# Kernel tuning notes

Measured on AMD Instinct MI355X. Metric: run time of the kernel, lower is better.

## Reference

```python
"""Hybrid decoder trunk: 2 layers of a macaron block with parallel head groups.

Per layer (pre-RMSNorm everywhere, plain residual adds):
  x += 1/2 * SwiGLU_1(RMSNorm(x))                         (macaron half-step FFN)
  h  = RMSNorm(x); P = h @ w_in                            (one combined input projection)
       P columns -> [q | k | v | forget logits | GLU value | GLU gate]
       group A: forgetting attention (FoX), 8 heads x 64, causal, swept in 128-query blocks
       group B: Conformer conv module, 512 channels: GLU -> causal depthwise conv (31)
                -> LayerNorm over channels -> swish
  x += concat(RMSNorm_A(attn), RMSNorm_B(conv)) @ w_out   (one output projection)
  x += CrossAttn(RMSNorm(x), RMSNorm(mem))                 (4 heads into 256 memory tokens)
  x += 1/2 * SwiGLU_2(RMSNorm(x))                          (macaron half-step FFN)
final RMSNorm.

Inputs:  x (BATCH, SEQ, D_MODEL) f32, mem (BATCH, 256, D_MODEL) f32, per-layer params stacked on a
         leading DEPTH axis.
Output:  (BATCH, SEQ, D_MODEL).
"""
import math
import jax, jax.numpy as jnp
from jax import lax

D_MODEL = 1024
BATCH = 8
SEQ = 2048
DEPTH = 2

N_MEM = 256
D_MIX = D_MODEL
D_ATTN = D_MIX // 2
D_CONV = D_MIX - D_ATTN
HEAD_DIM = 64
N_ATTN_HEADS = D_ATTN // HEAD_DIM
CONV_WIDTH = 31
Q_BLOCK = 128
N_XATTN_HEADS = 4
XATTN_HEAD_DIM = D_MODEL // N_XATTN_HEADS
D_FF = 2816
D_IN = 3 * D_ATTN + N_ATTN_HEADS + 2 * D_CONV
EPS = 1e-6
NEG_INF = -1e30


def rmsnorm(x, g):
    xf = x.astype(jnp.float32)
    y = xf * lax.rsqrt(jnp.mean(xf * xf, axis=-1, keepdims=True) + EPS)
    return (y * g.astype(jnp.float32)).astype(x.dtype)


def layernorm(x, g, b):
    xf = x.astype(jnp.float32)
    mu = jnp.mean(xf, axis=-1, keepdims=True)
    xc = xf - mu
    y = xc * lax.rsqrt(jnp.mean(xc * xc, axis=-1, keepdims=True) + EPS)
    return (y * g.astype(jnp.float32) + b.astype(jnp.float32)).astype(x.dtype)


def swiglu(h, w_gate, w_up, w_down):
    return (jax.nn.silu(h @ w_gate) * (h @ w_up)) @ w_down


def fox_attention(q, k, v, logf):
    """Forgetting attention. q,k,v: (B,S,H,Dh); logf: (B,S,H) float32 log forget gates.
    logit[t,s] = q_t.k_s / sqrt(Dh) + (c_t - c_s), c = cumsum(log f), s <= t."""
    B, S, H, Dh = q.shape
    scale = 1.0 / math.sqrt(Dh)
    c = jnp.transpose(jnp.cumsum(logf, axis=1), (0, 2, 1))
    outs = []
    for i in range(S // Q_BLOCK):
        q0, q1 = i * Q_BLOCK, (i + 1) * Q_BLOCK
        qb = q[:, q0:q1]
        kb = k[:, :q1]
        vb = v[:, :q1]
        s = jnp.einsum('bqhd,bkhd->bhqk', qb, kb).astype(jnp.float32) * scale
        s = s + c[:, :, q0:q1, None] - c[:, :, None, :q1]
        mask = (q0 + jnp.arange(Q_BLOCK))[:, None] >= jnp.arange(q1)[None, :]
        s = jnp.where(mask[None, None], s, NEG_INF)
        p = jax.nn.softmax(s, axis=-1).astype(v.dtype)
        outs.append(jnp.einsum('bhqk,bkhd->bqhd', p, vb))
    return jnp.concatenate(outs, axis=1)


def causal_depthwise_conv(u, w, b):
    """u: (B,S,C); w: (K,C); b: (C,). Left-padded so position t reads t-K+1..t."""
    C = u.shape[-1]
    kern = w.astype(u.dtype)[:, None, :]
    y = lax.conv_general_dilated(
        u, kern, window_strides=(1,), padding=[(CONV_WIDTH - 1, 0)],
        dimension_numbers=('NWC', 'WIO', 'NWC'), feature_group_count=C)
    return y + b.astype(u.dtype)


def hybrid_mix(h, w_in, b_f, conv_w, conv_b, ln_g, ln_b, attn_g, conv_g, w_out):
    B, S, _ = h.shape
    proj = h @ w_in
    splits = [D_ATTN, 2 * D_ATTN, 3 * D_ATTN, 3 * D_ATTN + N_ATTN_HEADS,
              3 * D_ATTN + N_ATTN_HEADS + D_CONV]
    q, k, v, f_logit, a, g = jnp.split(proj, splits, axis=-1)
    q = q.reshape(B, S, N_ATTN_HEADS, HEAD_DIM)
    k = k.reshape(B, S, N_ATTN_HEADS, HEAD_DIM)
    v = v.reshape(B, S, N_ATTN_HEADS, HEAD_DIM)
    logf = jax.nn.log_sigmoid((f_logit + b_f).astype(jnp.float32))
    attn = fox_attention(q, k, v, logf).reshape(B, S, D_ATTN)
    u = a * jax.nn.sigmoid(g)
    u = causal_depthwise_conv(u, conv_w, conv_b)
    u = jax.nn.silu(layernorm(u, ln_g, ln_b))
    y = jnp.concatenate([rmsnorm(attn, attn_g), rmsnorm(u, conv_g)], axis=-1)
    return y @ w_out


def memory_cross_attention(h, mem_n, w_q, w_kv, w_o):
    B, S, _ = h.shape
    q = (h @ w_q).reshape(B, S, N_XATTN_HEADS, XATTN_HEAD_DIM)
    kv = mem_n @ w_kv
    k, v = jnp.split(kv, 2, axis=-1)
    k = k.reshape(B, -1, N_XATTN_HEADS, XATTN_HEAD_DIM)
    v = v.reshape(B, -1, N_XATTN_HEADS, XATTN_HEAD_DIM)
    s = jnp.einsum('bqhd,bmhd->bhqm', q, k).astype(jnp.float32) / math.sqrt(XATTN_HEAD_DIM)
    p = jax.nn.softmax(s, axis=-1).astype(v.dtype)
    o = jnp.einsum('bhqm,bmhd->bqhd', p, v).reshape(B, S, D_MODEL)
    return o @ w_o


def setup_inputs(seed: int = 0) -> dict:
    key = jax.random.key(seed)
    ks = iter(jax.random.split(key, 32))
    L = DEPTH

    def w(shape, fan_in):
        return jax.random.normal(next(ks), shape, jnp.float32) * (fan_in ** -0.5)

    def gain(shape):
        return 1.0 + 0.02 * jax.random.normal(next(ks), shape, jnp.float32)

    def bias(shape):
        return 0.02 * jax.random.normal(next(ks), shape, jnp.float32)

    return {
        "x": jax.random.normal(next(ks), (BATCH, SEQ, D_MODEL), jnp.float32),
        "mem": jax.random.normal(next(ks), (BATCH, N_MEM, D_MODEL), jnp.float32),
        "ffn1_norm_g": gain((L, D_MODEL)),
        "ffn1_w_gate": w((L, D_MODEL, D_FF), D_MODEL),
        "ffn1_w_up": w((L, D_MODEL, D_FF), D_MODEL),
        "ffn1_w_down": w((L, D_FF, D_MODEL), D_FF),
        "mix_norm_g": gain((L, D_MODEL)),
        "w_in": w((L, D_MODEL, D_IN), D_MODEL),
        "b_f": jax.random.uniform(next(ks), (L, N_ATTN_HEADS), jnp.float32, 1.0, 6.0),
        "conv_w": w((L, CONV_WIDTH, D_CONV), CONV_WIDTH),
        "conv_b": bias((L, D_CONV)),
        "conv_ln_g": gain((L, D_CONV)),
        "conv_ln_b": bias((L, D_CONV)),
        "attn_out_g": gain((L, D_ATTN)),
        "conv_out_g": gain((L, D_CONV)),
        "w_out": w((L, D_MIX, D_MODEL), D_MIX),
        "xattn_norm_g": gain((L, D_MODEL)),
        "mem_norm_g": gain((L, D_MODEL)),
        "xattn_w_q": w((L, D_MODEL, D_MODEL), D_MODEL),
        "xattn_w_kv": w((L, D_MODEL, 2 * D_MODEL), D_MODEL),
        "xattn_w_o": w((L, D_MODEL, D_MODEL), D_MODEL),
        "ffn2_norm_g": gain((L, D_MODEL)),
        "ffn2_w_gate": w((L, D_MODEL, D_FF), D_MODEL),
        "ffn2_w_up": w((L, D_MODEL, D_FF), D_MODEL),
        "ffn2_w_down": w((L, D_FF, D_MODEL), D_FF),
        "final_norm_g": gain((D_MODEL,)),
    }


def reference(x, mem, ffn1_norm_g, ffn1_w_gate, ffn1_w_up, ffn1_w_down, mix_norm_g, w_in, b_f,
              conv_w, conv_b, conv_ln_g, conv_ln_b, attn_out_g, conv_out_g, w_out,
              xattn_norm_g, mem_norm_g, xattn_w_q, xattn_w_kv, xattn_w_o,
              ffn2_norm_g, ffn2_w_gate, ffn2_w_up, ffn2_w_down, final_norm_g):
    for l in range(DEPTH):
        x = x + 0.5 * swiglu(rmsnorm(x, ffn1_norm_g[l]), ffn1_w_gate[l], ffn1_w_up[l], ffn1_w_down[l])
        x = x + hybrid_mix(rmsnorm(x, mix_norm_g[l]), w_in[l], b_f[l], conv_w[l], conv_b[l],
                           conv_ln_g[l], conv_ln_b[l], attn_out_g[l], conv_out_g[l], w_out[l])
        x = x + memory_cross_attention(rmsnorm(x, xattn_norm_g[l]), rmsnorm(mem, mem_norm_g[l]),
                                       xattn_w_q[l], xattn_w_kv[l], xattn_w_o[l])
        x = x + 0.5 * swiglu(rmsnorm(x, ffn2_norm_g[l]), ffn2_w_gate[l], ffn2_w_up[l], ffn2_w_down[l])
    return rmsnorm(x, final_norm_g)
```

## Files before the change

### kernel.hip

```cpp
#include <hip/hip_runtime.h>
#include <cstdio>
#include <cstdint>
template <int X> __device__ __forceinline__ float swz_xor(float v) { return __int_as_float(__builtin_amdgcn_ds_swizzle(__float_as_int(v), (X << 10) | 0x1f)); }
__device__ __forceinline__ float sum_x32(float v) { auto rr = __builtin_amdgcn_permlane32_swap(__float_as_uint(v), __float_as_uint(v), false, false); return __uint_as_float(rr[0]) + __uint_as_float(rr[1]); }
__device__ __forceinline__ float max_x32(float v) { auto rr = __builtin_amdgcn_permlane32_swap(__float_as_uint(v), __float_as_uint(v), false, false); return fmaxf(__uint_as_float(rr[0]), __uint_as_float(rr[1])); }
__device__ __forceinline__ float wave_sum64(float v) { v += swz_xor<1>(v); v += swz_xor<2>(v); v += swz_xor<4>(v); v += swz_xor<8>(v); v += swz_xor<16>(v); return sum_x32(v); }
namespace pg8 {
#define PG8_LAS __attribute__((address_space(3)))
typedef unsigned short bf16_t;
typedef short bf16x8 __attribute__((ext_vector_type(8)));
typedef float f32x4 __attribute__((ext_vector_type(4)));
typedef float f32x2 __attribute__((ext_vector_type(2)));
typedef unsigned u32x4 __attribute__((ext_vector_type(4)));
constexpr int BM = 256, BK = 64, HALF = 128, HTB = HALF * BK * 2  , STAGE_BYTES = 8 * HTB, NXCD = 8, WGM = 8;

__host__ __device__ __forceinline__ int lds_byte(int r, int c) { const int st = (r >> 4) * 2 + (c >> 5), rr = r & 15, cc = c & 31, ob = rr * 64 + cc * 2; return st * 1024 + (ob ^ (((ob >> 9) & 1) << 5)); }
__host__ __device__ __forceinline__ void stage_rc(int b, int& R, int& C) { const int st = b / 1024, sb = b % 1024, swz = sb ^ (((sb >> 9) & 1) << 5); R = (st >> 1) * 16 + swz / 64; C = (st & 1) * 32 + (swz % 64) / 2; }
__host__ __device__ __forceinline__ int perm32(int rho) { const int n = rho >> 4, i = rho & 15; return 8 * (i >> 2) + 4 * n + (i & 3); }

struct Unit { int pm, pn; const char* a; const char* b; int aux; };
template <int LDA, int LDB, int K_> struct Gemm { static constexpr int lda = LDA, ldb = LDB, K = K_; };

__device__ __forceinline__ unsigned cvt_pk_bf16(float lo, float hi) { unsigned r; asm volatile("v_cvt_pk_bf16_f32 %0, %1, %2" : "=v"(r) : "v"(lo), "v"(hi)); return r; }


template <class Epi, class Sched, class Gemm, bool ALIGN_EPI = true, bool SP2 = true>
__device__ __forceinline__ void gemm_phase(PG8_LAS unsigned char* lds, const Gemm g, const Sched& S, const Epi& E, const int tid) {
    const int wid = __builtin_amdgcn_readfirstlane(tid >> 6), lane = tid & 63, wr = wid >> 2, wc = wid & 3, fr = lane & 15, fq = lane >> 4;
    constexpr int K = Gemm::K, nt = K / BK;
    unsigned voffA[2], voffB[2];
#pragma unroll
    for (int i = 0; i < 2; ++i) { int R, C; stage_rc(tid * 16 + i * 8192, R, C); const int Rb = Epi::PERM ? ((R & ~31) + perm32(R & 31)) : R;
        voffA[i] = (unsigned)(R * Gemm::lda + C) * 2u; voffB[i] = (unsigned)(Rb * Gemm::ldb + C) * 2u; }
    constexpr size_t kstep = (size_t)(BK * 2);
    constexpr size_t hstepA = (size_t)HALF * Gemm::lda * 2, hstepB = (size_t)HALF * Gemm::ldb * 2;
    const unsigned ldsw = (unsigned)wid * 1024u;
    const int aoff = lds_byte(wr * 64 + fr, fq * 8), boff = lds_byte(wc * 32 + fr, fq * 8);
#define PG8_SA(b, h) (((b) * 2 + (h)) * HTB)
#define PG8_SB(b, h) ((4 + (b) * 2 + (h)) * HTB)
#define PG8_STAGE(bufoff, gbase, voff) do { _Pragma("unroll") for (int _i = 0; _i < 2; ++_i) \
        __builtin_amdgcn_global_load_lds((const unsigned*)((const char*)(gbase) + (voff)[_i]), (PG8_LAS unsigned*)(lds + (bufoff) + ldsw + _i * 8192), 16, 0, 0); } while (0)
#define PG8_LDA(dst, b, h) do { _Pragma("unroll") for (int m = 0; m < 4; ++m) _Pragma("unroll") for (int k = 0; k < 2; ++k) dst[m][k] = *(const PG8_LAS bf16x8*)(lds + PG8_SA(b, h) + aoff + m * 2048 + k * 1024); } while (0)
#define PG8_LDB(dst, b, h) do { _Pragma("unroll") for (int n = 0; n < 2; ++n) _Pragma("unroll") for (int k = 0; k < 2; ++k) dst[n][k] = *(const PG8_LAS bf16x8*)(lds + PG8_SB(b, h) + boff + n * 2048 + k * 1024); } while (0)
#define PG8_MMA(ai, bj, At, Bt) do { __builtin_amdgcn_s_setprio(1); _Pragma("unroll") for (int m = 0; m < 4; ++m) _Pragma("unroll") for (int n = 0; n < 2; ++n) _Pragma("unroll") for (int k = 0; k < 2; ++k) \
        acc[ai][bj][m][n] = __builtin_amdgcn_mfma_f32_16x16x32_bf16(Bt[n][k], At[m][k], acc[ai][bj][m][n], 0, 0, 0); __builtin_amdgcn_s_setprio(0); } while (0)
#define PG8_WAIT_V(n) asm volatile("s_waitcnt vmcnt(" #n ")" ::: "memory")
#define PG8_WAIT_L(n) asm volatile("s_waitcnt lgkmcnt(" #n ")" ::: "memory")
#define PG8_BAR __builtin_amdgcn_s_barrier()
#define PG8_SCHED __builtin_amdgcn_sched_barrier(0)
    Unit cur, nxt; int ui = 0;
    if (!S.next(0, cur)) return;
    f32x4 acc[2][2][4][2];
#pragma unroll
    for (int a = 0; a < 2; ++a)
#pragma unroll
        for (int b = 0; b < 2; ++b)
#pragma unroll
            for (int m = 0; m < 4; ++m)
#pragma unroll
                for (int n = 0; n < 2; ++n) acc[a][b][m][n] = (f32x4){0.f, 0.f, 0.f, 0.f};
    bf16x8 At[4][2], B0[2][2], B1[2][2];
    const char* cA = cur.a; const char* cB = cur.b;
    if constexpr (SP2) {
        PG8_STAGE(PG8_SB(0, 0), cB, voffB); PG8_STAGE(PG8_SB(0, 1), cB + hstepB, voffB); PG8_STAGE(PG8_SA(0, 0), cA, voffA); PG8_STAGE(PG8_SA(0, 1), cA + hstepA, voffA);
        if (wr == 1) PG8_BAR;
        PG8_WAIT_V(2); PG8_BAR;
        PG8_STAGE(PG8_SB(1, 0), cB + kstep, voffB); PG8_STAGE(PG8_SA(1, 0), cA + kstep, voffA); PG8_STAGE(PG8_SB(1, 1), cB + hstepB + kstep, voffB);
        PG8_WAIT_V(6); PG8_BAR;
    } else {
        PG8_STAGE(PG8_SB(0, 0), cB, voffB); PG8_STAGE(PG8_SA(0, 0), cA, voffA); PG8_STAGE(PG8_SB(0, 1), cB + hstepB, voffB); PG8_STAGE(PG8_SA(0, 1), cA + hstepA, voffA);
        if (wr == 1) PG8_BAR;
        PG8_WAIT_V(4); PG8_BAR;
        PG8_STAGE(PG8_SB(1, 0), cB + kstep, voffB); PG8_STAGE(PG8_SA(1, 0), cA + kstep, voffA); PG8_STAGE(PG8_SB(1, 1), cB + hstepB + kstep, voffB);
        PG8_WAIT_V(6); PG8_BAR;
    }
    for (;;) {
        const bool has_next = S.next(ui + 1, nxt);
        const char* nA = has_next ? nxt.a : cA; const char* nB = has_next ? nxt.b : cB;
#pragma unroll 1
        for (int t = 0; t < nt; t += 2) {
            const bool last = (t == nt - 2);
            const char* a1 = cA + (size_t)(t + 1) * kstep;
            const char* a2 = last ? nA : cA + (size_t)(t + 2) * kstep; const char* b2 = last ? nB : cB + (size_t)(t + 2) * kstep;
            const char* a3 = a2 + kstep; const char* b3 = b2 + kstep;
            if constexpr (Epi::MIDK > 0) { if (t == Epi::MIDK) E.midk(acc, cur, wr, wc, fr, fq); }
            if constexpr (SP2) {
            PG8_LDB(B0, 0, 0); PG8_LDB(B1, 0, 1); PG8_SCHED; PG8_LDA(At, 0, 0); PG8_STAGE(PG8_SA(1, 1), a1 + hstepA, voffA);
            PG8_WAIT_V(8); PG8_WAIT_L(0); PG8_BAR; PG8_MMA(0, 0, At, B0); PG8_MMA(0, 1, At, B1); PG8_BAR; PG8_SCHED;
            PG8_LDA(At, 0, 1); PG8_STAGE(PG8_SB(0, 0), b2, voffB); PG8_STAGE(PG8_SB(0, 1), b2 + hstepB, voffB); PG8_STAGE(PG8_SA(0, 0), a2, voffA);
            PG8_WAIT_V(8); PG8_WAIT_L(0); PG8_BAR; PG8_MMA(1, 0, At, B0); PG8_MMA(1, 1, At, B1); PG8_BAR; PG8_SCHED;
            PG8_LDB(B0, 1, 0); PG8_LDB(B1, 1, 1); PG8_SCHED; PG8_LDA(At, 1, 0); PG8_STAGE(PG8_SA(0, 1), a2 + hstepA, voffA);
            PG8_WAIT_V(8); PG8_WAIT_L(0); PG8_BAR; PG8_MMA(0, 0, At, B0); PG8_MMA(0, 1, At, B1); PG8_BAR; PG8_SCHED;
            PG8_LDA(At, 1, 1); PG8_STAGE(PG8_SB(1, 0), b3, voffB); PG8_STAGE(PG8_SB(1, 1), b3 + hstepB, voffB); PG8_STAGE(PG8_SA(1, 0), a3, voffA);
            PG8_WAIT_V(8); PG8_WAIT_L(0); PG8_BAR; PG8_MMA(1, 0, At, B0); PG8_MMA(1, 1, At, B1); PG8_BAR; PG8_SCHED;
            } else {
            PG8_LDB(B0, 0, 0); PG8_SCHED; PG8_LDA(At, 0, 0); PG8_STAGE(PG8_SA(1, 1), a1 + hstepA, voffA);
            PG8_WAIT_L(8); PG8_BAR; PG8_WAIT_L(0); PG8_MMA(0, 0, At, B0); PG8_BAR; PG8_SCHED;
            PG8_LDB(B1, 0, 1); PG8_STAGE(PG8_SB(0, 0), b2, voffB);
            PG8_BAR; PG8_WAIT_L(0); PG8_MMA(0, 1, At, B1); PG8_BAR;
            PG8_LDA(At, 0, 1); PG8_STAGE(PG8_SA(0, 0), a2, voffA);
            PG8_BAR; PG8_WAIT_L(0); PG8_MMA(1, 0, At, B0); PG8_BAR; PG8_SCHED;
            PG8_STAGE(PG8_SB(0, 1), b2 + hstepB, voffB);
            PG8_WAIT_V(6); PG8_BAR; PG8_MMA(1, 1, At, B1); PG8_BAR;
            PG8_LDB(B0, 1, 0); PG8_SCHED; PG8_LDA(At, 1, 0); PG8_STAGE(PG8_SA(0, 1), a2 + hstepA, voffA);
            PG8_WAIT_L(8); PG8_BAR; PG8_WAIT_L(0); PG8_MMA(0, 0, At, B0); PG8_BAR; PG8_SCHED;
            PG8_LDB(B1, 1, 1); PG8_STAGE(PG8_SB(1, 0), b3, voffB);
            PG8_BAR; PG8_WAIT_L(0); PG8_MMA(0, 1, At, B1); PG8_BAR;
            PG8_LDA(At, 1, 1); PG8_STAGE(PG8_SA(1, 0), a3, voffA);
            PG8_BAR; PG8_WAIT_L(0); PG8_MMA(1, 0, At, B0); PG8_BAR; PG8_SCHED;
            PG8_STAGE(PG8_SB(1, 1), b3 + hstepB, voffB);
            PG8_WAIT_V(6); PG8_BAR; PG8_MMA(1, 1, At, B1); PG8_BAR;
            }
        }
        if constexpr (ALIGN_EPI) { if (wr == 0) PG8_BAR; }
        E(acc, cur, wr, wc, fr, fq);
        if (!has_next) break;
#pragma unroll
        for (int a = 0; a < 2; ++a)
#pragma unroll
            for (int b = 0; b < 2; ++b)
#pragma unroll
                for (int m = 0; m < 4; ++m)
#pragma unroll
                    for (int n = 0; n < 2; ++n) acc[a][b][m][n] = (f32x4){0.f, 0.f, 0.f, 0.f};
        cur = nxt; cA = nA; cB = nB; ++ui;
        if constexpr (ALIGN_EPI) { if (wr == 1) PG8_BAR; }
    }
    PG8_WAIT_V(0);
    if constexpr (!ALIGN_EPI) { if (wr == 0) PG8_BAR; }
    PG8_BAR;
#undef PG8_SA
#undef PG8_SB
#undef PG8_STAGE
#undef PG8_LDA
#undef PG8_LDB
#undef PG8_MMA
#undef PG8_WAIT_V
#undef PG8_WAIT_L
#undef PG8_BAR
#undef PG8_SCHED
}
}
namespace pg8 {
constexpr float LOG2E = 1.4426950408889634f;
constexpr float RMS_EPS = 1e-6f;

template <int kind, int nM, int nN, size_t sA, size_t sB, size_t batchB = 0>
struct SchedT {
    static constexpr int nwg = nM * nN, G = 256;
    int c; const char* A; const char* B;
    __device__ __forceinline__ void init(int c_, const void* A_, const void* B_) { c = c_; A = (const char*)A_; B = (const char*)B_; }
    __device__ __forceinline__ bool next(int i, Unit& u) const {
        const int L = i * G + c; if (L >= nwg) return false;
        if constexpr (kind <= 1) {
            int wgid = L; { constexpr int q = nwg / NXCD, r = nwg % NXCD; const int xcd = wgid % NXCD, off = wgid / NXCD; wgid = (xcd < r ? xcd * (q + 1) : r * (q + 1) + (xcd - r) * q) + off; }
            constexpr int nig = WGM * nN; const int gid = wgid / nig, fm = gid * WGM, gsz = (nM - fm) < WGM ? (nM - fm) : WGM;
            u.pm = fm + ((wgid % nig) % gsz); u.pn = (wgid % nig) / gsz;
            u.a = A + (size_t)u.pm * sA; u.b = B + (size_t)u.pn * sB + (kind == 1 ? (size_t)(u.pm >> 3) * batchB : (size_t)0); u.aux = 0;
        } else if constexpr (kind == 2) {
            const int b_ = L >> 4, h = (L >> 2) & 3, t4 = L & 3;
            u.pm = b_ * 4 + h; u.pn = t4;
            u.a = A + ((size_t)b_ * 256 * 2048 + (size_t)h * 256) * 2; u.b = B + ((size_t)t4 * 256 * 1024 + (size_t)h * 256) * 2;
            u.aux = b_ * 1048576 + (h * 256) * 1024 + t4 * 256;
        } else {
            const int b_ = L >> 4, h = (L >> 2) & 3, t4 = L & 3;
            u.pm = t4; u.pn = b_ * 4 + h;
            u.a = A + ((size_t)t4 * 256 * 1024 + (size_t)h * 256) * 2; u.b = B + ((size_t)b_ * 256 * 2048 + 1024 + (size_t)h * 256) * 2;
            u.aux = b_ * 1048576 + (t4 * 256) * 1024 + h * 256;
        }
        return true;
    }
};

__device__ __forceinline__ void store8(bf16_t* p, const f32x4 v0, const f32x4 v1) {
    u32x4 w; w.x = cvt_pk_bf16(v0[0], v0[1]); w.y = cvt_pk_bf16(v0[2], v0[3]); w.z = cvt_pk_bf16(v1[0], v1[1]); w.w = cvt_pk_bf16(v1[2], v1[3]); *(u32x4*)p = w;
}
__device__ __forceinline__ float sigmoidf_fast(float z) { return __builtin_amdgcn_rcpf(1.0f + __builtin_amdgcn_exp2f(-z * LOG2E)); }
__device__ __forceinline__ f32x4 sig4(f32x4 z) { f32x4 r; r[0] = sigmoidf_fast(z[0]); r[1] = sigmoidf_fast(z[1]); r[2] = sigmoidf_fast(z[2]); r[3] = sigmoidf_fast(z[3]); return r; }

struct EpiSwiGLU {
    static constexpr bool PERM = true; static constexpr int MIDK = 0;
    bf16_t* H; const float* ss; static constexpr int ldh = 2816;
    __device__ __forceinline__ void midk(f32x4 (&)[2][2][4][2], const Unit&, int, int, int, int) const {}
    __device__ __forceinline__ void operator()(f32x4 (&acc)[2][2][4][2], const Unit& u, int wr, int wc, int fr, int fq) const {
        const int row0 = u.pm * BM + wr * 64 + fr, col0 = u.pn * HALF + wc * 32 + 8 * fq;
#pragma unroll
        for (int ai = 0; ai < 2; ++ai)
#pragma unroll
            for (int m = 0; m < 4; ++m) {
                const int row = row0 + ai * HALF + m * 16;
                const float rs = __builtin_amdgcn_rsqf(ss[row] * (1.0f / 1024.0f) + RMS_EPS);
                const f32x4 g0 = acc[ai][0][m][0] * rs, g1 = acc[ai][0][m][1] * rs, u0 = acc[ai][1][m][0] * rs, u1 = acc[ai][1][m][1] * rs;
                store8(H + (size_t)row * ldh + col0, g0 * sig4(g0) * u0, g1 * sig4(g1) * u1);
            }
    }
};

template <int MIDK_>
struct EpiResid {
    static constexpr bool PERM = true; static constexpr int MIDK = MIDK_;
    const float* xin; float* xout; bf16_t* xb; float* ssn; const float* ssa; float alpha;
    __device__ __forceinline__ void midk(f32x4 (&acc)[2][2][4][2], const Unit& u, int wr, int wc, int fr, int fq) const {
        const int row0 = u.pm * BM + wr * 64 + fr;
#pragma unroll
        for (int ai = 0; ai < 2; ++ai)
#pragma unroll
            for (int m = 0; m < 4; ++m) {
                const float rs = __builtin_amdgcn_rsqf(ssa[row0 + ai * HALF + m * 16] * (1.0f / 512.0f) + RMS_EPS);
#pragma unroll
                for (int bj = 0; bj < 2; ++bj)
#pragma unroll
                    for (int n = 0; n < 2; ++n) acc[ai][bj][m][n] *= rs;
            }
    }
    __device__ __forceinline__ void operator()(f32x4 (&acc)[2][2][4][2], const Unit& u, int wr, int wc, int fr, int fq) const {
        const int row0 = u.pm * BM + wr * 64 + fr, col0 = u.pn * BM + wc * 32 + 8 * fq;
#pragma unroll
        for (int ai = 0; ai < 2; ++ai)
#pragma unroll
            for (int m = 0; m < 4; ++m) {
                const int row = row0 + ai * HALF + m * 16; float q = 0.f;
#pragma unroll
                for (int bj = 0; bj < 2; ++bj) {
                    const size_t off = (size_t)row * 1024 + col0 + bj * HALF;
                    const f32x4 r0 = *(const f32x4*)(xin + off), r1 = *(const f32x4*)(xin + off + 4);
                    const f32x4 v0 = r0 + acc[ai][bj][m][0] * alpha, v1 = r1 + acc[ai][bj][m][1] * alpha;
                    *(f32x4*)(xout + off) = v0; *(f32x4*)(xout + off + 4) = v1;
                    store8(xb + off, v0, v1);
                    q += (v0[0] * v0[0] + v0[1] * v0[1]) + (v0[2] * v0[2] + v0[3] * v0[3]) + (v1[0] * v1[0] + v1[1] * v1[1]) + (v1[2] * v1[2] + v1[3] * v1[3]);
                }
                q += swz_xor<16>(q); q = sum_x32(q);
                if (fq == 0) atomicAdd(ssn + row, q);
            }
    }
};

struct EpiWin {
    static constexpr bool PERM = true; static constexpr int MIDK = 0;
    bf16_t *Y, *KB, *VB, *UB; float* LOGFT; const float* ss; const float* bfp; float qscale;
    __device__ __forceinline__ void midk(f32x4 (&)[2][2][4][2], const Unit&, int, int, int, int) const {}
    __device__ __forceinline__ void operator()(f32x4 (&acc)[2][2][4][2], const Unit& u, int wr, int wc, int fr, int fq) const {
        const int row0 = u.pm * BM + wr * 64 + fr, cw = wc * 32 + 8 * fq; const int pn = u.pn;
#pragma unroll
        for (int ai = 0; ai < 2; ++ai)
#pragma unroll
            for (int m = 0; m < 4; ++m) {
                const int row = row0 + ai * HALF + m * 16;
                const float rs = __builtin_amdgcn_rsqf(ss[row] * (1.0f / 1024.0f) + RMS_EPS);
                if (pn < 6) {
                    bf16_t* base; int ld; float sc = rs;
                    if (pn < 2) { base = Y + pn * BM; ld = 1024; sc = rs * qscale; } else if (pn < 4) { base = KB + (pn - 2) * BM; ld = 512; } else { base = VB + (pn - 4) * BM; ld = 512; }
#pragma unroll
                    for (int bj = 0; bj < 2; ++bj) store8(base + (size_t)row * ld + bj * HALF + cw, acc[ai][bj][m][0] * sc, acc[ai][bj][m][1] * sc);
                } else if (pn < 10) {
                    const f32x4 a0 = acc[ai][0][m][0] * rs, a1 = acc[ai][0][m][1] * rs, g0 = acc[ai][1][m][0] * rs, g1 = acc[ai][1][m][1] * rs;
                    store8(UB + (size_t)row * 512 + (pn - 6) * HALF + cw, a0 * sig4(g0), a1 * sig4(g1));
                } else {
                    if (wc == 0 && fq == 0) {
                        const int b = row >> 11, t = row & 2047;
#pragma unroll
                        for (int n = 0; n < 2; ++n)
#pragma unroll
                            for (int e = 0; e < 4; ++e) {
                                const int h = 4 * n + e; const float z = acc[ai][0][m][n][e] * rs + bfp[h];
                                LOGFT[(size_t)(b * 8 + h) * 2048 + t] = fminf(z, 0.f) - log1pf(expf(-fabsf(z)));
                            }
                    }
                }
            }
    }
};

struct EpiRowScale {
    static constexpr bool PERM = true; static constexpr int MIDK = 0;
    bf16_t* O; const float* ssr; float scale; static constexpr int ldc = 2048;
    __device__ __forceinline__ void midk(f32x4 (&)[2][2][4][2], const Unit&, int, int, int, int) const {}
    __device__ __forceinline__ void operator()(f32x4 (&acc)[2][2][4][2], const Unit& u, int wr, int wc, int fr, int fq) const {
        const int row0 = u.pm * BM + wr * 64 + fr, col0 = u.pn * BM + wc * 32 + 8 * fq;
#pragma unroll
        for (int ai = 0; ai < 2; ++ai)
#pragma unroll
            for (int m = 0; m < 4; ++m) {
                const int row = row0 + ai * HALF + m * 16;
                const float rs = (ssr ? __builtin_amdgcn_rsqf(ssr[row] * (1.0f / 1024.0f) + RMS_EPS) : 1.0f) * scale;
#pragma unroll
                for (int bj = 0; bj < 2; ++bj) store8(O + (size_t)row * ldc + col0 + bj * HALF, acc[ai][bj][m][0] * rs, acc[ai][bj][m][1] * rs);
            }
    }
};

struct EpiAux {
    static constexpr bool PERM = true; static constexpr int MIDK = 0;
    bf16_t* O; float scale; static constexpr int ldc = 1024;
    __device__ __forceinline__ void midk(f32x4 (&)[2][2][4][2], const Unit&, int, int, int, int) const {}
    __device__ __forceinline__ void operator()(f32x4 (&acc)[2][2][4][2], const Unit& u, int wr, int wc, int fr, int fq) const {
        bf16_t* base = O + u.aux + (size_t)(wr * 64 + fr) * ldc + wc * 32 + 8 * fq;
#pragma unroll
        for (int ai = 0; ai < 2; ++ai)
#pragma unroll
            for (int m = 0; m < 4; ++m)
#pragma unroll
                for (int bj = 0; bj < 2; ++bj) store8(base + (size_t)(ai * HALF + m * 16) * ldc + bj * HALF, acc[ai][bj][m][0] * scale, acc[ai][bj][m][1] * scale);
    }
};

struct EpiSoftmax {
    static constexpr bool PERM = true; static constexpr int MIDK = 0;
    bf16_t* XP; const float* ss; PG8_LAS float* scr;
    __device__ __forceinline__ void midk(f32x4 (&)[2][2][4][2], const Unit&, int, int, int, int) const {}
    __device__ __forceinline__ void operator()(f32x4 (&acc)[2][2][4][2], const Unit& u, int wr, int wc, int fr, int fq) const {
        const int row0 = u.pm * BM + wr * 64 + fr, col0 = u.pn * BM + wc * 32 + 8 * fq;
        PG8_LAS float* TM = scr; PG8_LAS float* TS = scr + 1024;
        float rs[2][4];
#pragma unroll
        for (int ai = 0; ai < 2; ++ai)
#pragma unroll
            for (int m = 0; m < 4; ++m) {
                const int rl = ai * HALF + wr * 64 + m * 16 + fr;
                rs[ai][m] = __builtin_amdgcn_rsqf(ss[u.pm * BM + rl] * (1.0f / 1024.0f) + RMS_EPS);
                float v = -3.0e38f;
#pragma unroll
                for (int bj = 0; bj < 2; ++bj)
#pragma unroll
                    for (int n = 0; n < 2; ++n) { const f32x4 x = acc[ai][bj][m][n]; v = fmaxf(v, fmaxf(fmaxf(x[0], x[1]), fmaxf(x[2], x[3]))); }
                v = fmaxf(v, swz_xor<16>(v)); v = max_x32(v);
                if (fq == 0) TM[rl * 4 + wc] = v * rs[ai][m];
            }
        asm volatile("s_waitcnt lgkmcnt(0)" ::: "memory"); __builtin_amdgcn_s_barrier(); asm volatile("" ::: "memory");
#pragma unroll
        for (int ai = 0; ai < 2; ++ai)
#pragma unroll
            for (int m = 0; m < 4; ++m) {
                const int rl = ai * HALF + wr * 64 + m * 16 + fr;
                const f32x4 t = *(const PG8_LAS f32x4*)(TM + rl * 4);
                const float mrow = fmaxf(fmaxf(t[0], t[1]), fmaxf(t[2], t[3]));
                float s = 0.f;
#pragma unroll
                for (int bj = 0; bj < 2; ++bj)
#pragma unroll
                    for (int n = 0; n < 2; ++n) { f32x4 x = acc[ai][bj][m][n] * rs[ai][m] - mrow;
                        x[0] = __builtin_amdgcn_exp2f(x[0]); x[1] = __builtin_amdgcn_exp2f(x[1]); x[2] = __builtin_amdgcn_exp2f(x[2]); x[3] = __builtin_amdgcn_exp2f(x[3]);
                        acc[ai][bj][m][n] = x; s += (x[0] + x[1]) + (x[2] + x[3]); }
                s += swz_xor<16>(s); s = sum_x32(s);
                if (fq == 0) TS[rl * 4 + wc] = s;
            }
        asm volatile("s_waitcnt lgkmcnt(0)" ::: "memory"); __builtin_amdgcn_s_barrier(); asm volatile("" ::: "memory");
#pragma unroll
        for (int ai = 0; ai < 2; ++ai)
#pragma unroll
            for (int m = 0; m < 4; ++m) {
                const int rl = ai * HALF + wr * 64 + m * 16 + fr;
                const f32x4 t = *(const PG8_LAS f32x4*)(TS + rl * 4);
                const float inv = __builtin_amdgcn_rcpf((t[0] + t[1]) + (t[2] + t[3]));
#pragma unroll
                for (int bj = 0; bj < 2; ++bj) store8(XP + (size_t)(u.pm * BM + rl) * 1024 + col0 + bj * HALF, acc[ai][bj][m][0] * inv, acc[ai][bj][m][1] * inv);
            }
    }
};
}
#include <hip/hip_bf16.h>
namespace attn_body {
using bf16=__hip_bfloat16;
using bf16x8=__attribute__((ext_vector_type(8)))short;
using s16x4=__attribute__((ext_vector_type(4)))short;
using f32x16=__attribute__((ext_vector_type(16)))float;
using f32x4_t=__attribute__((ext_vector_type(4)))float;
using u32x4=__attribute__((ext_vector_type(4)))unsigned;
#define ATT_LAS __attribute__((address_space(3)))
constexpr int BATCH=8,NHEAD=8,SEQ=2048,D=64,QP=1024,KP=512;
constexpr int NW=8,QBLK=32,QB=QBLK*NW,KVBLK=64,NQB=SEQ/QB;
__device__ __forceinline__ int crow(int r,int hi){return (r&3)+8*(r>>2)+4*hi;}
#define SBAR() __builtin_amdgcn_sched_barrier(0)
__device__ __forceinline__ void cmask(f32x16&p0,f32x16&p1,int jb,int qrel,int hi){
  const float NEG=-INFINITY; int kb=64*jb+4*hi;
  #pragma unroll
  for(int r=0;r<16;++r){int kv=kb+(r&3)+8*(r>>2); if(kv>qrel)p0[r]=NEG; if(kv+32>qrel)p1[r]=NEG;}
}
constexpr int NSLOT=3, SLOTB=8192;
constexpr int LDS_K=0, LDS_V=NSLOT*SLOTB, LDS_WS=2*NSLOT*SLOTB, LDS_OST=LDS_WS+NW*64*4, LDS_CB=LDS_OST+NW*4096  , LDS_WT=LDS_CB+SEQ*4, LDS_BYTES=LDS_WT+64;
__device__ __forceinline__ void glds16(const void*gsrc,unsigned lds_dst){unsigned keep;
  asm volatile("s_mov_b32 %0, m0\n\ts_mov_b32 m0, %2\n\ts_nop 0\n\tglobal_load_lds_dwordx4 %1, off\n\ts_mov_b32 m0, %0":"=&s"(keep):"v"(gsrc),"s"(lds_dst):"memory");}
__device__ __forceinline__ float max3f(float a,float b,float c){float r;asm("v_max3_f32 %0, %1, %2, %3":"=v"(r):"v"(a),"v"(b),"v"(c));return r;}
__device__ __forceinline__ float max2f(float a,float b){float r;asm("v_max_f32_e32 %0, %1, %2":"=v"(r):"v"(a),"v"(b));return r;}
__device__ __forceinline__ float fadd_s(float a,float b){float r;asm("v_add_f32_e32 %0, %1, %2":"=v"(r):"v"(a),"v"(b));return r;}
__device__ __forceinline__ float fsub_s(float a,float b){float r;asm("v_sub_f32_e32 %0, %1, %2":"=v"(r):"v"(a),"v"(b));return r;}
typedef float f32x2_t __attribute__((ext_vector_type(2))); typedef __bf16 bf16x2_t __attribute__((ext_vector_type(2)));
__device__ __forceinline__ unsigned cvtpk_s(float lo,float hi){f32x2_t v={lo,hi};bf16x2_t b=__builtin_convertvector(v,bf16x2_t);return __builtin_bit_cast(unsigned,b);}
#define WAIT_BAR(N) asm volatile("s_waitcnt vmcnt(" #N ") lgkmcnt(0)\n\ts_barrier":::"memory")

__device__ __forceinline__ void qkt(f32x16&p0,f32x16&p1,const char*Kslot,const bf16x8*qr,const f32x16&negm,int r32,int hi){
  const char*kb=Kslot+hi*1024+r32*16;
  #pragma unroll
  for(int d0=0;d0<4;++d0){
    const bf16x8 b0=*reinterpret_cast<const bf16x8*>(kb+d0*2048);
    const bf16x8 b1=*reinterpret_cast<const bf16x8*>(kb+d0*2048+512);
    if(d0==0){p0=__builtin_amdgcn_mfma_f32_32x32x16_bf16(b0,qr[0],negm,0,0,0);p1=__builtin_amdgcn_mfma_f32_32x32x16_bf16(b1,qr[0],negm,0,0,0);}
    else{p0=__builtin_amdgcn_mfma_f32_32x32x16_bf16(b0,qr[d0],p0,0,0,0);p1=__builtin_amdgcn_mfma_f32_32x32x16_bf16(b1,qr[d0],p1,0,0,0);}}
}
typedef ATT_LAS const char* lds_cptr;
typedef short v4i16_t __attribute__((ext_vector_type(4)));
__device__ __forceinline__ void kload8(bf16x8*kf,lds_cptr kp){
  kf[0]=*(const ATT_LAS bf16x8*)(kp);      kf[1]=*(const ATT_LAS bf16x8*)(kp+512);
  kf[2]=*(const ATT_LAS bf16x8*)(kp+2048); kf[3]=*(const ATT_LAS bf16x8*)(kp+2560);
  kf[4]=*(const ATT_LAS bf16x8*)(kp+4096); kf[5]=*(const ATT_LAS bf16x8*)(kp+4608);
  kf[6]=*(const ATT_LAS bf16x8*)(kp+6144); kf[7]=*(const ATT_LAS bf16x8*)(kp+6656);
}
__device__ __forceinline__ void kload2(bf16x8*kf,lds_cptr kp,int j){ kf[2*j]=*(const ATT_LAS bf16x8*)(kp+j*2048); kf[2*j+1]=*(const ATT_LAS bf16x8*)(kp+j*2048+512); }
__device__ __forceinline__ s16x4 vtr(lds_cptr p){ return __builtin_bit_cast(s16x4,__builtin_amdgcn_ds_read_tr16_b64_v4i16((ATT_LAS v4i16_t*)p)); }
__device__ __forceinline__ float rowmax(const f32x16&p0,const f32x16&p1){
  float a=max3f(p0[0],p0[1],p1[0]),b=max3f(p0[2],p0[3],p1[1]);a=max3f(a,p1[2],p1[3]);
  #pragma unroll
  for(int r=4;r<16;r+=4){a=max3f(a,p0[r],p0[r+1]);b=max3f(b,p0[r+2],p0[r+3]);a=max3f(a,p1[r],p1[r+1]);b=max3f(b,p1[r+2],p1[r+3]);}
  const float m=max2f(a,b);
  auto rr=__builtin_amdgcn_permlane32_swap(__float_as_uint(m),__float_as_uint(m),false,false);
  return max2f(__uint_as_float(rr[0]),__uint_as_float(rr[1]));
}
__device__ __forceinline__ void pv(f32x16*o,int vb,bf16x8 pa0,bf16x8 pa1,bf16x8 pa2,bf16x8 pa3){
  #pragma unroll
  for(int d0=0;d0<2;++d0){s16x4 lo[4],hi[4];
    #pragma unroll
    for(int ks=0;ks<4;++ks){
      asm volatile("ds_read_b64_tr_b16 %0,%1 offset:%c2":"=&v"(lo[ks]):"v"(vb),"i"(d0*4096+ks*1024):"memory");
      asm volatile("ds_read_b64_tr_b16 %0,%1 offset:%c2":"=&v"(hi[ks]):"v"(vb),"i"(d0*4096+ks*1024+512):"memory");}
    asm volatile("s_waitcnt lgkmcnt(0)":::"memory");SBAR();
    #define PK(k) (bf16x8){lo[k][0],lo[k][1],lo[k][2],lo[k][3],hi[k][0],hi[k][1],hi[k][2],hi[k][3]}
    o[d0]=__builtin_amdgcn_mfma_f32_32x32x16_bf16(pa0,PK(0),o[d0],0,0,0);
    o[d0]=__builtin_amdgcn_mfma_f32_32x32x16_bf16(pa1,PK(1),o[d0],0,0,0);
    o[d0]=__builtin_amdgcn_mfma_f32_32x32x16_bf16(pa2,PK(2),o[d0],0,0,0);
    o[d0]=__builtin_amdgcn_mfma_f32_32x32x16_bf16(pa3,PK(3),o[d0],0,0,0);
    #undef PK
  }
}
__device__ __forceinline__ void scan_bias(const float*LOGFT,int bh,char*shm,const int tid){
  const int lane=tid&63,wid=tid>>6;
  ATT_LAS float*cb=(ATT_LAS float*)(shm+LDS_CB); ATT_LAS float*wt=(ATT_LAS float*)(shm+LDS_WT);
  const f32x4_t v=*(const f32x4_t*)(LOGFT+(size_t)bh*SEQ+4*tid);
  const float s0=v[0],s1=s0+v[1],s2=s1+v[2],s3=s2+v[3];
  float incl=s3;
  #pragma unroll
  for(int o=1;o<64;o<<=1){const float n=__int_as_float(__builtin_amdgcn_ds_bpermute((lane-o)<<2,__float_as_int(incl))); if(lane>=o)incl+=n;}
  if(lane==63)wt[wid]=incl;
  asm volatile("s_waitcnt lgkmcnt(0)\n\ts_barrier":::"memory");
  float woff=0.f;
  #pragma unroll
  for(int w=0;w<8;++w){const float x=wt[w]; if(w<wid)woff+=x;}
  const float ex=woff+incl-s3; const float L2E=-1.4426950408889634f;
  f32x4_t o4; o4[0]=(ex+s0)*L2E;o4[1]=(ex+s1)*L2E;o4[2]=(ex+s2)*L2E;o4[3]=(ex+s3)*L2E;
  *(ATT_LAS f32x4_t*)(cb+4*tid)=o4;
  asm volatile("s_waitcnt lgkmcnt(0)\n\ts_barrier":::"memory");
}
template<int THRL> __device__ __forceinline__ void attn_unit(int b,int h,int qb,const bf16*Q,const bf16*K,const bf16*V,bf16*O,float*ssa,char*shm,const int tid){
  const int lane=tid&63,r32=lane&31,hi=lane>>5; const int wid=__builtin_amdgcn_readfirstlane(tid>>6);
  const long rowbase=(long)b*SEQ; const int q0=qb*QB;
  const bf16*Qw=Q+(rowbase+q0+wid*QBLK)*QP+h*D;
  const bf16*Kh=K+rowbase*KP+h*D,*Vh=V+rowbase*KP+h*D;
  const unsigned lds0=(unsigned)(uintptr_t)shm;
  float*wsf=(float*)(shm+LDS_WS)+wid*64;
  const ATT_LAS float*cbh=(const ATT_LAS float*)(shm+LDS_CB)+4*hi;
  const bf16*ksrc=Kh+(long)lane*KP+wid*8;
  const bf16*vsrc=Vh+(long)(16*(wid&3)+(lane>>2))*KP+(wid>>2)*32+(lane&3)*8;
  const unsigned kdst=lds0+LDS_K+wid*1024, vdst=lds0+LDS_V+wid*1024;
  #define DMA_K(t,slot) glds16(ksrc+(long)(t)*KVBLK*KP,(unsigned)__builtin_amdgcn_readfirstlane(kdst+(slot)))
  #define DMA_V(t,slot) glds16(vsrc+(long)(t)*KVBLK*KP,(unsigned)__builtin_amdgcn_readfirstlane(vdst+(slot)))
  const int vb0=(int)(lds0+LDS_V)+((lane>>4)&1)*32+(lane&3)*8+(4*hi+((lane&15)>>2))*64;
  const char*Kbase=shm+LDS_K; bf16x8 kf[8];
  const lds_cptr shm3=(lds_cptr)shm; const lds_cptr kp0=shm3+LDS_K+hi*1024+r32*16; const lds_cptr vp0=shm3+LDS_V+((lane>>4)&1)*32+(lane&3)*8+(4*hi+((lane&15)>>2))*64;
  const int NT=(q0+QB)/KVBLK;
  DMA_K(0,0);DMA_V(0,0);DMA_K(1,SLOTB);
  bf16x8 qr[4];
  #pragma unroll
  for(int d0=0;d0<4;++d0)qr[d0]=*reinterpret_cast<const bf16x8*>(&Qw[(long)r32*QP+d0*16+hi*8]);
  float mhat=0.f,l_reg=0.f;f32x16 o[2];o[0]=f32x16{};o[1]=f32x16{};f32x16 negm=f32x16{};asm volatile("":"+v"(negm));
  const int qrel=wid*QBLK+r32;
  #define CMASK(P0,P1,t) do{int jb_=(t)-(NT-4); if(jb_>=0)cmask(P0,P1,jb_,qrel,hi);}while(0)
  #define ADDB(P0,P1,t) do{ const ATT_LAS float*cbt_=cbh+64*(t); \
    _Pragma("unroll") for(int j_=0;j_<4;++j_){ const f32x4_t b0_=*(const ATT_LAS f32x4_t*)(cbt_+8*j_), b1_=*(const ATT_LAS f32x4_t*)(cbt_+32+8*j_); \
      _Pragma("unroll") for(int i_=0;i_<4;++i_){P0[4*j_+i_]+=b0_[i_];P1[4*j_+i_]+=b1_[i_];} } }while(0)
  bool resc=false;
  #define START(P0,P1) do{ const float rm=rowmax(P0,P1); resc=false; \
    { const float dl=rm; mhat=fadd_s(mhat,dl); \
      _Pragma("unroll") for(int r=0;r<16;++r){P0[r]=fsub_s(P0[r],dl);P1[r]=fsub_s(P1[r],dl);} \
      _Pragma("unroll") for(int r=0;r<16;++r)negm[r]=-mhat; asm volatile("":"+v"(negm)); } \
    _Pragma("unroll") for(int r=0;r<16;++r)P0[r]=__builtin_amdgcn_exp2f(P0[r]); }while(0)
  #define RESC() do{ if(resc){ asm volatile("s_waitcnt lgkmcnt(0)":::"memory"); \
      _Pragma("unroll") for(int d_=0;d_<2;++d_) _Pragma("unroll") for(int r=0;r<16;++r)o[d_][r]*=wsf[crow(r,hi)]; } }while(0)
  f32x16 pA0,pA1,pB0,pB1;
  int sl_prev=0,sl_cur=0,sl_next=SLOTB;
  #define ROT() do{sl_prev=sl_cur;sl_cur=sl_next;sl_next=(sl_next==(NSLOT-1)*SLOTB)?0:sl_next+SLOTB;}while(0)
  DMA_K(2,2*SLOTB);
  WAIT_BAR(3);
  qkt(pA0,pA1,Kbase,qr,negm,r32,hi);asm volatile("s_nop 15\n\ts_nop 7":"+v"(pA0),"+v"(pA1));ADDB(pA0,pA1,0);asm volatile("s_nop 3":"+v"(pA0),"+v"(pA1));CMASK(pA0,pA1,0);
  START(pA0,pA1);
  _Pragma("unroll") for(int r=0;r<16;++r)pA1[r]=__builtin_amdgcn_exp2f(pA1[r]);
  WAIT_BAR(0);
  DMA_K(3,0);DMA_V(1,SLOTB);
  ROT();
  kload8(kf,kp0+sl_cur);
  WAIT_BAR(2);
  s16x4 vlo[8],vhi[8]; u32x4 pw0,pw1,pw2,pw3;
  #define PKW(P,B) cvtpk_s(P[B],P[B+1])
  #define PAF(k) __builtin_bit_cast(bf16x8,pw##k)
  #define VFR(i) (bf16x8){vlo[i][0],vlo[i][1],vlo[i][2],vlo[i][3],vhi[i][0],vhi[i][1],vhi[i][2],vhi[i][3]}
  #define PIN(x) asm volatile("":"+v"(x))
  #define MX3(a,b,c) __builtin_fmaxf(__builtin_fmaxf((a),(b)),(c))
  #define GAPA(MF,A0,A1,A2,A3,W0,W1,PW) do{ MF; sacc+=A0; sacc+=A1; sacc+=A2; sacc+=A3; PIN(sacc); W0; W1; PIN(PW); SBAR(); }while(0)
  #define EX(v) __builtin_amdgcn_exp2f(v)
  #define GAPB(MF,X,B) do{ MF; X[B]=EX(X[B]); X[B+1]=EX(X[B+1]); X[B+2]=EX(X[B+2]); X[B+3]=EX(X[B+3]); PIN(X); SBAR(); }while(0)
  #define VRD(i) do{ vlo[i]=vtr(vp_+(((i)>>2)*4096+((i)&3)*1024)); vhi[i]=vtr(vp_+(((i)>>2)*4096+((i)&3)*1024+512)); }while(0)
  #define KRD(G,j) do{ if(G){ kload2(kf,kp0+sl_next,j); SBAR(); } }while(0)
  #define STEP(C0,C1,P0,P1,t,GK,GV,GL) do{ SBAR(); \
    const lds_cptr vp_=vp0+sl_prev; \
    VRD(0); SBAR(); float sacc=(P0[0]+P0[1]); \
    GAPA(C0=__builtin_amdgcn_mfma_f32_32x32x16_bf16(kf[0],qr[0],negm,0,0,0), P0[2],P0[3],P0[4],P0[5],     pw0[0]=PKW(P0,0), pw0[1]=PKW(P0,2), pw0); \
    VRD(4); SBAR(); GAPA(C1=__builtin_amdgcn_mfma_f32_32x32x16_bf16(kf[1],qr[0],negm,0,0,0), P0[6],P0[7],P0[8],P0[9],     pw0[2]=PKW(P0,4), pw0[3]=PKW(P0,6), pw0); \
    VRD(1); SBAR(); GAPA(C0=__builtin_amdgcn_mfma_f32_32x32x16_bf16(kf[2],qr[1],C0,0,0,0),   P0[10],P0[11],P0[12],P0[13], pw1[0]=PKW(P0,8), pw1[1]=PKW(P0,10), pw1); \
    VRD(5); SBAR(); GAPA(C1=__builtin_amdgcn_mfma_f32_32x32x16_bf16(kf[3],qr[1],C1,0,0,0),   P0[14],P0[15],P1[0],P1[1],   pw1[2]=PKW(P0,12),pw1[3]=PKW(P0,14), pw1); \
    VRD(2); SBAR(); GAPA(C0=__builtin_amdgcn_mfma_f32_32x32x16_bf16(kf[4],qr[2],C0,0,0,0),   P1[2],P1[3],P1[4],P1[5],     pw2[0]=PKW(P1,0), pw2[1]=PKW(P1,2), pw2); \
    VRD(6); SBAR(); GAPA(C1=__builtin_amdgcn_mfma_f32_32x32x16_bf16(kf[5],qr[2],C1,0,0,0),   P1[6],P1[7],P1[8],P1[9],     pw2[2]=PKW(P1,4), pw2[3]=PKW(P1,6), pw2); \
    VRD(3); SBAR(); GAPA(C0=__builtin_amdgcn_mfma_f32_32x32x16_bf16(kf[6],qr[3],C0,0,0,0),   P1[10],P1[11],P1[12],P1[13], pw3[0]=PKW(P1,8), pw3[1]=PKW(P1,10), pw3); \
    VRD(7); SBAR(); GAPA(C1=__builtin_amdgcn_mfma_f32_32x32x16_bf16(kf[7],qr[3],C1,0,0,0),   P1[14],P1[15],0.f,0.f,       pw3[2]=PKW(P1,12),pw3[3]=PKW(P1,14), pw3); \
    l_reg+=sacc; \
    if(GK){DMA_K((t)+3,sl_cur);} if(GV){DMA_V((t)+1,sl_next);} \
    ADDB(C0,C1,t); \
    CMASK(C0,C1,t); \
    { float a=MX3(C0[0],C0[1],C1[0]),b=MX3(C0[2],C0[3],C1[1]); a=MX3(a,C1[2],C1[3]); \
      _Pragma("unroll") for(int r=4;r<16;r+=4){a=MX3(a,C0[r],C0[r+1]);b=MX3(b,C0[r+2],C0[r+3]);a=MX3(a,C1[r],C1[r+1]);b=MX3(b,C1[r+2],C1[r+3]);} \
      float rm=__builtin_fmaxf(a,b); { auto rr=__builtin_amdgcn_permlane32_swap(__float_as_uint(rm),__float_as_uint(rm),false,false); rm=__builtin_fmaxf(__uint_as_float(rr[0]),__uint_as_float(rr[1])); } \
      resc=false; \
      if(__builtin_expect(__any(rm>(float)THRL),0)){ const float dl=__builtin_fmaxf(rm,0.f); mhat+=dl; \
        _Pragma("unroll") for(int r=0;r<16;++r){C0[r]-=dl;C1[r]-=dl;} \
        _Pragma("unroll") for(int r=0;r<16;++r)negm[r]=-mhat; asm volatile("":"+v"(negm)); \
        const float f=__builtin_amdgcn_exp2f(-dl); l_reg*=f; if(hi==0)wsf[r32]=f; resc=true; } } \
    SBAR(); \
    GAPB(o[0]=__builtin_amdgcn_mfma_f32_32x32x16_bf16(PAF(0),VFR(0),o[0],0,0,0), C0,0); \
    GAPB(o[1]=__builtin_amdgcn_mfma_f32_32x32x16_bf16(PAF(0),VFR(4),o[1],0,0,0), C0,4); \
    KRD(GL,0); GAPB(o[0]=__builtin_amdgcn_mfma_f32_32x32x16_bf16(PAF(1),VFR(1),o[0],0,0,0), C0,8); \
    KRD(GL,1); GAPB(o[1]=__builtin_amdgcn_mfma_f32_32x32x16_bf16(PAF(1),VFR(5),o[1],0,0,0), C0,12); \
    KRD(GL,2); GAPB(o[0]=__builtin_amdgcn_mfma_f32_32x32x16_bf16(PAF(2),VFR(2),o[0],0,0,0), C1,0); \
    KRD(GL,3); GAPB(o[1]=__builtin_amdgcn_mfma_f32_32x32x16_bf16(PAF(2),VFR(6),o[1],0,0,0), C1,4); \
    GAPB(o[0]=__builtin_amdgcn_mfma_f32_32x32x16_bf16(PAF(3),VFR(3),o[0],0,0,0), C1,8); \
    GAPB(o[1]=__builtin_amdgcn_mfma_f32_32x32x16_bf16(PAF(3),VFR(7),o[1],0,0,0), C1,12); \
    }while(0)
  int t=1;
  #undef CMASK
  #define CMASK(P0,P1,t) do{}while(0)
  for(;t+5<NT;t+=2){
    STEP(pB0,pB1,pA0,pA1,t,true,true,true);     WAIT_BAR(2); RESC(); ROT();
    STEP(pA0,pA1,pB0,pB1,t+1,true,true,true);   WAIT_BAR(2); RESC(); ROT();
  }
  #undef CMASK
  #define CMASK(P0,P1,t) do{int jb_=(t)-(NT-4); if(jb_>=0)cmask(P0,P1,jb_,qrel,hi);}while(0)
  #define ENDW(tt) do{ if((tt)+3<NT){WAIT_BAR(2);} else if((tt)+2<NT){WAIT_BAR(1);} else {WAIT_BAR(0);} }while(0)
  for(;t+1<NT;t+=2){
    STEP(pB0,pB1,pA0,pA1,t,(t+3<NT),(t+1<NT),(t+1<NT));       ENDW(t);   RESC(); ROT();
    STEP(pA0,pA1,pB0,pB1,t+1,(t+4<NT),(t+2<NT),(t+2<NT));     ENDW(t+1); RESC(); ROT();
  }
  STEP(pB0,pB1,pA0,pA1,NT-1,false,false,false); RESC();
  { float sacc=pB0[0]+pB0[1]; _Pragma("unroll") for(int r=2;r<16;++r)sacc+=pB0[r]; _Pragma("unroll") for(int r=0;r<16;++r)sacc+=pB1[r]; l_reg+=sacc;
    pw0=(u32x4){PKW(pB0,0),PKW(pB0,2),PKW(pB0,4),PKW(pB0,6)};pw1=(u32x4){PKW(pB0,8),PKW(pB0,10),PKW(pB0,12),PKW(pB0,14)};pw2=(u32x4){PKW(pB1,0),PKW(pB1,2),PKW(pB1,4),PKW(pB1,6)};pw3=(u32x4){PKW(pB1,8),PKW(pB1,10),PKW(pB1,12),PKW(pB1,14)};
    SBAR(); pv(o,vb0+sl_cur,PAF(0),PAF(1),PAF(2),PAF(3)); }
  #undef PKW
  #undef PAF
  #undef VFR
  #undef PIN
  #undef MX3
  #undef GAPA
  #undef GAPB
  #undef EX
  #undef VRD
  #undef KRD
  #undef STEP
  #undef ENDW
  {auto rr=__builtin_amdgcn_permlane32_swap(__float_as_uint(l_reg),__float_as_uint(l_reg),false,false);l_reg=__uint_as_float(rr[0])+__uint_as_float(rr[1]);}
  if(hi==0)wsf[32+r32]=l_reg;asm volatile("s_waitcnt lgkmcnt(0)":::"memory");
  float rli[16];
  #pragma unroll
  for(int r=0;r<16;++r)rli[r]=__builtin_amdgcn_rcpf(wsf[32+crow(r,hi)]);
  bf16*Ow=O+(rowbase+q0+wid*QBLK)*QP+h*D;
  float*ssw=ssa+rowbase+q0+wid*QBLK;
  { bf16*stg=(bf16*)(shm+LDS_OST)+wid*2048;
    #pragma unroll
    for(int r=0;r<16;++r){const int orow=crow(r,hi);
      #pragma unroll
      for(int d0=0;d0<2;++d0)stg[orow*64+d0*32+r32]=__float2bfloat16(o[d0][r]*rli[r]);}
    asm volatile("s_waitcnt lgkmcnt(0)":::"memory");
    #pragma unroll
    for(int i=0;i<4;++i){const int row=i*8+(lane>>3),ch=lane&7; const u32x4 v=*(const u32x4*)(stg+row*64+ch*8); *(u32x4*)(Ow+(long)row*QP+ch*8)=v;
      float q=0.f;
      #pragma unroll
      for(int e=0;e<4;++e){const float lo=__uint_as_float(v[e]<<16),hi2=__uint_as_float(v[e]&0xffff0000u); q+=lo*lo+hi2*hi2;}
      q+=swz_xor<1>(q);q+=swz_xor<2>(q);q+=swz_xor<4>(q);
      if(ch==0)atomicAdd(ssw+row,q);} }
  asm volatile("s_waitcnt lgkmcnt(0)\n\ts_barrier":::"memory");
  #undef DMA_K
  #undef DMA_V
  #undef CMASK
  #undef ADDB
  #undef START
  #undef RESC
  #undef ROT
}
#undef SBAR
#undef WAIT_BAR

constexpr int CONV_W=31, CONV_C=512, CONV_TOK=64, CONV_ROWS=CONV_TOK+CONV_W-1;
__device__ __forceinline__ float wsum64(float v){ return wave_sum64(v); }
__device__ __forceinline__ void conv_unit(int unit,const bf16*UB,const float*cw,const float*cbias,const float*lng,const float*lnb,bf16*Y,char*shm,const int tid){
  const int lane=tid&63,wid=tid>>6;
  const int b=unit>>5,t0=(unit&31)*CONV_TOK;
  ATT_LAS u32x4*L=(ATT_LAS u32x4*)shm;
  for(int idx=tid;idx<CONV_ROWS*64;idx+=512){
    const int row=idx>>6,ch=idx&63,t=t0-(CONV_W-1)+row;
    u32x4 v=(u32x4){0u,0u,0u,0u};
    if(t>=0)v=*(const u32x4*)(UB+((size_t)b*SEQ+t)*CONV_C+ch*8);
    L[idx]=v;
  }
  __syncthreads();
  float acc[8][8];
  { const f32x4_t b0=*(const f32x4_t*)(cbias+8*lane),b1=*(const f32x4_t*)(cbias+8*lane+4);
    #pragma unroll
    for(int tt=0;tt<8;++tt){acc[tt][0]=b0[0];acc[tt][1]=b0[1];acc[tt][2]=b0[2];acc[tt][3]=b0[3];acc[tt][4]=b1[0];acc[tt][5]=b1[1];acc[tt][6]=b1[2];acc[tt][7]=b1[3];} }
  #pragma unroll 1
  for(int j=0;j<CONV_W;++j){
    const f32x4_t w0=*(const f32x4_t*)(cw+j*CONV_C+8*lane),w1=*(const f32x4_t*)(cw+j*CONV_C+8*lane+4);
    #pragma unroll
    for(int tt=0;tt<8;++tt){
      const u32x4 u=L[(wid*8+tt+j)*64+lane];
      acc[tt][0]+=w0[0]*__uint_as_float(u[0]<<16); acc[tt][1]+=w0[1]*__uint_as_float(u[0]&0xffff0000u);
      acc[tt][2]+=w0[2]*__uint_as_float(u[1]<<16); acc[tt][3]+=w0[3]*__uint_as_float(u[1]&0xffff0000u);
      acc[tt][4]+=w1[0]*__uint_as_float(u[2]<<16); acc[tt][5]+=w1[1]*__uint_as_float(u[2]&0xffff0000u);
      acc[tt][6]+=w1[2]*__uint_as_float(u[3]<<16); acc[tt][7]+=w1[3]*__uint_as_float(u[3]&0xffff0000u);
    }
  }
  const f32x4_t g0=*(const f32x4_t*)(lng+8*lane),g1=*(const f32x4_t*)(lng+8*lane+4),e0=*(const f32x4_t*)(lnb+8*lane),e1=*(const f32x4_t*)(lnb+8*lane+4);
  const float gg[8]={g0[0],g0[1],g0[2],g0[3],g1[0],g1[1],g1[2],g1[3]},bb[8]={e0[0],e0[1],e0[2],e0[3],e1[0],e1[1],e1[2],e1[3]};
  #pragma unroll
  for(int tt=0;tt<8;++tt){
    float s=0.f;
    #pragma unroll
    for(int e=0;e<8;++e)s+=acc[tt][e];
    const float mu=wsum64(s)*(1.0f/CONV_C);
    float q=0.f;
    #pragma unroll
    for(int e=0;e<8;++e){acc[tt][e]-=mu;q+=acc[tt][e]*acc[tt][e];}
    const float rstd=__builtin_amdgcn_rsqf(wsum64(q)*(1.0f/CONV_C)+1e-6f);
    float q2=0.f;
    #pragma unroll
    for(int e=0;e<8;++e){float y=acc[tt][e]*rstd*gg[e]+bb[e]; y=y*__builtin_amdgcn_rcpf(1.0f+__builtin_amdgcn_exp2f(-y*1.4426950408889634f)); acc[tt][e]=y;q2+=y*y;}
    const float r2=__builtin_amdgcn_rsqf(wsum64(q2)*(1.0f/CONV_C)+1e-6f);
    u32x4 w;
    w[0]=cvtpk_s(acc[tt][0]*r2,acc[tt][1]*r2);w[1]=cvtpk_s(acc[tt][2]*r2,acc[tt][3]*r2);w[2]=cvtpk_s(acc[tt][4]*r2,acc[tt][5]*r2);w[3]=cvtpk_s(acc[tt][6]*r2,acc[tt][7]*r2);
    *(u32x4*)(Y+((size_t)b*SEQ+t0+wid*8+tt)*QP+CONV_C+8*lane)=w;
  }
  __syncthreads();
}
}
constexpr int NWAVES = 8;
constexpr int M = 16384, DM = 1024, DFF = 2816, SEQ = 2048, NBATCH = 8, NMEMROWS = 2048, NLAYER = 2;
constexpr size_t MiB = 1u << 20;
constexpr size_t WS_CTL = 0, CTL_ZERO_BYTES = 2 * MiB;
constexpr size_t WS_W = 2 * MiB;
constexpr size_t W_LAYER = 97 * MiB / 2;
constexpr size_t WO_1A = 0, WO_1B = 11 * MiB, WO_IN = WO_1B + 11 * MiB / 2, WO_OUT = WO_IN + 11 * MiB / 2, WO_XQ = WO_OUT + 2 * MiB, WO_XKV = WO_XQ + 2 * MiB, WO_XO = WO_XKV + 4 * MiB,
                 WO_2A = WO_XO + 2 * MiB, WO_2B = WO_2A + 11 * MiB;
static_assert(WO_2B + 11 * MiB / 2 == W_LAYER, "weight map");
constexpr size_t WS_XB = 100 * MiB;
constexpr size_t WS_MKV = 132 * MiB;
constexpr size_t WS_MEMB = 148 * MiB;
constexpr size_t WS_R1 = 152 * MiB;
constexpr size_t R1_H = 0;
constexpr size_t R1_Y = 0, R1_KB = 32 * MiB, R1_VB = 48 * MiB, R1_UB = 64 * MiB, R1_LOGF = 80 * MiB;
constexpr size_t R1_XP = 0, R1_WQK = 64 * MiB, R1_WVO = 80 * MiB;
constexpr size_t WS_END = 248 * MiB;
constexpr int CW_BAR = 4096;
constexpr size_t CTL_SS = 256 * 1024;
constexpr size_t CTL_SSA = CTL_SS + 9 * (size_t)M * 4, CTL_SSM = CTL_SSA + 2 * (size_t)M * 4;
static_assert(CTL_SSM + 2048 * 4 <= CTL_ZERO_BYTES, "ctl map");
constexpr int RING_OFF = 0, RING_BYTES = 131072;
constexpr int EPI_SCR_OFF = RING_BYTES;
constexpr int LDSCTL_OFF = RING_BYTES + 8192, MISC_OFF = LDSCTL_OFF + 320;
constexpr int LDS_BYTES = 147456;
static_assert(MISC_OFF + 128 <= LDS_BYTES, "LDS map");

#define GAS __attribute__((address_space(1)))
#define LAS __attribute__((address_space(3)))
typedef unsigned short bf16;
typedef unsigned v4u __attribute__((ext_vector_type(4)));
typedef float f32x4 __attribute__((ext_vector_type(4)));
typedef GAS unsigned gu32;
#define RLX_AGENT __ATOMIC_RELAXED, __HIP_MEMORY_SCOPE_AGENT
#define LDS_WAIT() asm volatile("s_waitcnt lgkmcnt(0)" ::: "memory")
__device__ __forceinline__ unsigned f2bf(float f) { unsigned u = __builtin_bit_cast(unsigned, f); return (u + 0x7fffu + ((u >> 16) & 1u)) >> 16; }
__device__ __forceinline__ unsigned pk2(float lo, float hi) { return f2bf(lo) | (f2bf(hi) << 16); }

#define XB_TMO      128
#define XB_XCNT(j)  (256  + 64 * (j))
#define XB_XSUB(j)  (1280 + 64 * (j))
#define XB_XGEN(j)  (2304 + 64 * (j))
#define XB_TOP      3328
#define XB_TOPGEN   3392
#define XCD_BAR_WORDS 3456
#define XB_SPIN_CAP (1u << 18)
__device__ __forceinline__ unsigned xb_ld(unsigned* p)              { return __hip_atomic_load(p, __ATOMIC_RELAXED, __HIP_MEMORY_SCOPE_AGENT); }
__device__ __forceinline__ unsigned xb_add(unsigned* p, unsigned v) { return __hip_atomic_fetch_add(p, v, __ATOMIC_RELAXED, __HIP_MEMORY_SCOPE_AGENT); }
__device__ __forceinline__ unsigned xb_xcc_id() { return (unsigned)__builtin_amdgcn_s_getreg((3 << 11) | 20) & 0xFu; }
#define XB_SPIN(cond, bar) do { unsigned _sp = 0; while (cond) { __builtin_amdgcn_s_sleep(1); \
    if ((++_sp & 255u) == 0u) { if (xb_ld(&(bar)[XB_TMO])) break; if (_sp > XB_SPIN_CAP) { atomicAdd(&(bar)[XB_TMO], 1u); break; } } } } while (0)
struct XcdBarrier { unsigned* bar; unsigned x; volatile LAS unsigned* st; };
__device__ __forceinline__ XcdBarrier xcd_barrier_post(unsigned* bar, volatile LAS unsigned* st) {
    XcdBarrier b; b.bar = bar; b.x = xb_xcc_id(); b.st = st;
    if (threadIdx.x == 0) (void)xb_add(&bar[XB_XCNT(b.x)], 1u);
    return b;
}
__device__ __forceinline__ void xcd_barrier_complete(unsigned* bar, unsigned x, unsigned& nloc, unsigned& nx) {
    const unsigned G = gridDim.x * gridDim.y * gridDim.z;
    unsigned sum, cnt, mine, sp = 0u;
    for (;;) {
        sum = 0u; cnt = 0u; mine = 0u;
#pragma unroll
        for (unsigned j = 0; j < 16; ++j) { const unsigned c = xb_ld(&bar[XB_XCNT(j)]); sum += c; cnt += (c > 0u) ? 1u : 0u; mine = (j == x) ? c : mine; }
        if (sum == G) break;
        __builtin_amdgcn_s_sleep(1);
        if ((++sp & 255u) == 0u) { if (xb_ld(&bar[XB_TMO])) break; if (sp > XB_SPIN_CAP) { atomicAdd(&bar[XB_TMO], 1u); break; } }
    }
    nloc = mine > 0u ? mine : 1u; nx = cnt > 0u ? cnt : 1u;
}
__device__ __forceinline__ void xcd_barrier(const XcdBarrier& b) {
    asm volatile("s_waitcnt vmcnt(0)" ::: "memory");
    __syncthreads();
    if (threadIdx.x == 0) {
        unsigned* bar = b.bar;
        __builtin_amdgcn_s_waitcnt(0);
        unsigned nloc = b.st[0], nx = b.st[1];
        if (nloc == 0u) { xcd_barrier_complete(bar, b.x, nloc, nx); b.st[0] = nloc; b.st[1] = nx; }
        const unsigned old = xb_add(&bar[XB_XSUB(b.x)], 1u);
        const unsigned gen = old / nloc;
        if (old + 1u == (gen + 1u) * nloc) {
            __builtin_amdgcn_fence(__ATOMIC_RELEASE, "agent");
            asm volatile("s_waitcnt vmcnt(0)" ::: "memory");
            const unsigned og = xb_add(&bar[XB_TOP], 1u);
            const unsigned tg = og / nx;
            if (og + 1u == (tg + 1u) * nx) xb_add(&bar[XB_TOPGEN], 1u);
            else XB_SPIN(xb_ld(&bar[XB_TOPGEN]) == tg, bar);
            __builtin_amdgcn_fence(__ATOMIC_ACQUIRE, "agent");
            xb_add(&bar[XB_XGEN(b.x)], 1u);
            asm volatile("s_waitcnt vmcnt(0)" ::: "memory");
        } else {
            XB_SPIN(xb_ld(&bar[XB_XGEN(b.x)]) == gen, bar);
            __builtin_amdgcn_fence(__ATOMIC_ACQUIRE, "agent");
            asm volatile("s_waitcnt vmcnt(0)" ::: "memory");
        }
    }
    __syncthreads();
}

__device__ __forceinline__ float wave_sum(float v) { return wave_sum64(v); }
__device__ __forceinline__ void tr_item(const float* W, int ldw, int col0, int nvalid, int k0, const float* gain, int gsplit, const float* gain2, bf16* WT, int ldt, int drow0, LAS float* scr, int lane) {
#pragma unroll 8
    for (int i = 0; i < 32; ++i) { const int kk = 2 * i + (lane >> 5), n = lane & 31, k = k0 + kk;
        float v = (n < nvalid) ? W[(size_t)k * ldw + col0 + n] : 0.f;
        if (gain) v *= (k < gsplit ? gain[k] : gain2[k - gsplit]);
        scr[kk * 33 + n] = v; }
    LDS_WAIT(); asm volatile("" ::: "memory");
    const int c = lane & 7;
#pragma unroll
    for (int j = 0; j < 4; ++j) { const int n = (lane >> 3) + 8 * j; const LAS float* s = scr + (8 * c) * 33 + n;
        v4u o; o.x = pk2(s[0 * 33], s[1 * 33]); o.y = pk2(s[2 * 33], s[3 * 33]); o.z = pk2(s[4 * 33], s[5 * 33]); o.w = pk2(s[6 * 33], s[7 * 33]);
        *(GAS v4u*)(WT + (size_t)(drow0 + n) * ldt + k0 + 8 * c) = o; }
    LDS_WAIT(); asm volatile("" ::: "memory");
}
__device__ __forceinline__ void tr_item64(const float* W, int ldw, int col0, int nvalid, int k0, const float* gain, int gsplit, const float* gain2, bf16* WT, int ldt, int drow0, int lane) {
    float v[64];
    const float* src = W + (size_t)k0 * ldw + col0 + lane; const bool ok = lane < nvalid;
#pragma unroll
    for (int j = 0; j < 64; ++j) v[j] = ok ? src[(size_t)j * ldw] : 0.f;
    if (gain) {
#pragma unroll
        for (int j = 0; j < 64; ++j) { const int k = k0 + j; v[j] *= (k < gsplit ? gain[k] : gain2[k - gsplit]); }
    }
    bf16* dst = WT + (size_t)(drow0 + lane) * ldt + k0;
#pragma unroll
    for (int c = 0; c < 8; ++c) { v4u o; o.x = pk2(v[8 * c], v[8 * c + 1]); o.y = pk2(v[8 * c + 2], v[8 * c + 3]); o.z = pk2(v[8 * c + 4], v[8 * c + 5]); o.w = pk2(v[8 * c + 6], v[8 * c + 7]);
        *(GAS v4u*)(dst + 8 * c) = o; }
}
__device__ __forceinline__ void row_to_bf16(const float* xrow, bf16* orow, float* ssp, int lane) {
    const GAS f32x4* xr = (const GAS f32x4*)xrow + lane;
    f32x4 v[4]; float s = 0.f;
#pragma unroll
    for (int j = 0; j < 4; ++j) { v[j] = xr[64 * j]; s += (v[j].x * v[j].x + v[j].y * v[j].y) + (v[j].z * v[j].z + v[j].w * v[j].w); }
    s = wave_sum(s);
    GAS unsigned long long* o8 = (GAS unsigned long long*)orow + lane;
#pragma unroll
    for (int j = 0; j < 4; ++j) o8[64 * j] = (unsigned long long)pk2(v[j].x, v[j].y) | ((unsigned long long)pk2(v[j].z, v[j].w) << 32);
    if (lane == 0) *ssp = s;
}

struct Args { const float* in[26]; float* out; unsigned char* ws; int ph_lo, ph_hi, li, pad; };

enum { PH_PRO = 0, PH_L0 = 1, PH_PER_LAYER = 9, PH_FINAL = PH_L0 + 2 * PH_PER_LAYER, PH_COUNT = PH_FINAL + 1 };

#define WSP() ({ unsigned char* w_ = args.ws; asm volatile("" : "+s"(w_)); w_; })
#define INP(i) ({ int i_ = __builtin_amdgcn_readfirstlane(i); asm volatile("" : "+s"(i_)); args.in[i_]; })
#define XPTR() ({ float* x_ = args.out; asm volatile("" : "+s"(x_)); x_; })
#define TID() ({ int w_ = wid_s; asm volatile("" : "+s"(w_)); int t_ = (w_ << 6) | (int)__builtin_amdgcn_mbcnt_hi(~0u, __builtin_amdgcn_mbcnt_lo(~0u, 0u)); asm volatile("" : "+v"(t_)); t_; })

constexpr size_t T1K = (size_t)256 * 1024 * 2, TFF = (size_t)256 * 2816 * 2;
using G_1024 = pg8::Gemm<1024, 1024, 1024>; using G_down = pg8::Gemm<2816, 2816, 2816>; using G_qk = pg8::Gemm<2048, 1024, 256>; using G_vo = pg8::Gemm<1024, 2048, 256>;
using S_up = pg8::SchedT<0, 64, 22, T1K, T1K>; using S_mkv = pg8::SchedT<0, 8, 8, T1K, T1K>; using S_down = pg8::SchedT<0, 64, 4, TFF, TFF>; using S_win = pg8::SchedT<0, 64, 11, T1K, T1K>;
using S_sq = pg8::SchedT<0, 64, 4, T1K, T1K>; using S_xb = pg8::SchedT<1, 64, 4, T1K, T1K, (size_t)1024 * 1024 * 2>; using S_qk = pg8::SchedT<2, 128, 1, 0, 0>; using S_vo = pg8::SchedT<3, 128, 1, 0, 0>;

#ifndef PROBE_MASK
#define PROBE_MASK 0
#endif
#ifndef PROBE_REPS
#define PROBE_REPS 1
#endif
#ifndef PROBE_BARS
#define PROBE_BARS 0
#endif
#define NREP(k) (((PROBE_MASK >> (k)) & 1) ? (PROBE_REPS + 1) : 1)
#define REP_LOOP(k) _Pragma("unroll 1") for (int rep_ = 0; rep_ < NREP(k); ++rep_)
#define SHADOW(k) (NREP(k) > 1 && rep_ + 1 < NREP(k))
#define REP_SEAM(k) do { if (SHADOW(k)) GRIDBAR(); } while (0)
constexpr size_t CTL_DUMMY = 1 * MiB;

__global__ void __launch_bounds__(NWAVES * 64, 2) mega_fwd(Args args) {
    extern __shared__ __attribute__((aligned(16))) unsigned char lds[];
    LAS unsigned char* ldsp = (LAS unsigned char*)lds;
    volatile LAS unsigned* MISC = (volatile LAS unsigned*)(ldsp + MISC_OFF);
    constexpr int G = 256; const int bx = blockIdx.x;
    const int wid_s = __builtin_amdgcn_readfirstlane(threadIdx.x >> 6);
    for (int u = threadIdx.x; u < (LDS_BYTES - LDSCTL_OFF) / 4; u += NWAVES * 64) ((LAS unsigned*)(ldsp + LDSCTL_OFF))[u] = 0u;
    __syncthreads();
    (void)xcd_barrier_post((unsigned*)(args.ws + WS_CTL) + CW_BAR + args.li * XCD_BAR_WORDS, MISC + 8);
#define PHLO() ({ int i_ = 0; asm volatile("" : "+s"(i_)); (&args.ph_lo)[i_]; })
#define PHHI() ({ int i_ = 1; asm volatile("" : "+s"(i_)); (&args.ph_lo)[i_]; })
#define PHLI() ({ int i_ = 2; asm volatile("" : "+s"(i_)); (&args.ph_lo)[i_]; })
#define IN(k) (PHLO() <= (k) && (k) < PHHI())
#define GRIDBAR() do { XcdBarrier bar_; bar_.bar = (unsigned*)(WSP() + WS_CTL) + CW_BAR + PHLI() * XCD_BAR_WORDS; bar_.x = xb_xcc_id(); bar_.st = MISC + 8; xcd_barrier(bar_); } while (0)
#define SEAM(k) do { if (IN(k) && IN((k) + 1)) { XcdBarrier bar_; bar_.bar = (unsigned*)(WSP() + WS_CTL) + CW_BAR + PHLI() * XCD_BAR_WORDS; bar_.x = xb_xcc_id(); bar_.st = MISC + 8; xcd_barrier(bar_); } } while (0)
    constexpr float QSCALE = 0.125f * 1.4426950408889634f, XSCALE = 0.0625f * 1.4426950408889634f;

    if (IN(PH_PRO)) REP_LOOP(9) {
        unsigned char* ws = WSP(); const int tid = TID();
        const int lane = tid & 63, wave = __builtin_amdgcn_readfirstlane(tid >> 6);
        const int gw = bx * NWAVES + wave, NGW = G * NWAVES;
        constexpr int I_GU = 2 * 16 * 44, I_DN = 44 * 16, I_IN = 16 * 41, I_SQ = 16 * 16, I_KV = 16 * 32, I_WQ = 256;
        constexpr int L_ITEMS = 2 * (I_GU + I_DN) + I_IN + I_SQ + I_KV + I_SQ + I_WQ, W_ITEMS = NLAYER * L_ITEMS, X_ITEMS = M / 4, MEM_ITEMS = NMEMROWS / 4;
#pragma unroll 1
        for (int it = gw; it < W_ITEMS + X_ITEMS + MEM_ITEMS; it += NGW) {
            if (it < W_ITEMS) {
                const int l = it / L_ITEMS; int r = it % L_ITEMS;
                unsigned char* wl = ws + WS_W + (size_t)l * W_LAYER;
                if (r < 2 * (I_GU + I_DN)) {
                    const int f = r / (I_GU + I_DN); r %= (I_GU + I_DN);
                    if (r < I_GU) { const int which = r / (16 * 44), q = r % (16 * 44), kb = q / 44, nb = q % 44, j0 = nb * 64;
                        const float* w = INP(which ? (f ? 23 : 4) : (f ? 22 : 3)) + (size_t)l * DM * DFF; const float* gn = INP(f ? 21 : 2) + l * DM;
                        tr_item64(w, DFF, j0, 64, kb * 64, gn, 1 << 30, gn, (bf16*)(wl + (f ? WO_2A : WO_1A)), DM, 256 * (j0 / 128) + which * 128 + (j0 % 128), lane); }
                    else { r -= I_GU; const int kb = r / 16, nb = r % 16; const float* w = INP(f ? 24 : 5) + (size_t)l * DFF * DM;
                        tr_item64(w, DM, nb * 64, 64, kb * 64, nullptr, 0, w, (bf16*)(wl + (f ? WO_2B : WO_1B)), DFF, nb * 64, lane); }
                    continue;
                }
                r -= 2 * (I_GU + I_DN);
                if (r < I_IN) {
                    const int kb = r / 41, nb = r % 41; int col0, nvalid = 64, drow0;
                    if (nb < 24) { col0 = nb * 64; drow0 = col0; }
                    else if (nb == 24) { col0 = 1536; nvalid = 8; drow0 = 2560; }
                    else if (nb < 33) { const int ch = (nb - 25) * 64; col0 = 1544 + ch; drow0 = 1536 + 256 * (ch / 128) + (ch % 128); }
                    else { const int ch = (nb - 33) * 64; col0 = 2056 + ch; drow0 = 1536 + 256 * (ch / 128) + 128 + (ch % 128); }
                    const float* w = INP(7) + (size_t)l * DM * 2568; const float* gn = INP(6) + l * DM;
                    tr_item64(w, 2568, col0, nvalid, kb * 64, gn, 1 << 30, gn, (bf16*)(wl + WO_IN), DM, drow0, lane); continue; }
                r -= I_IN;
                if (r < I_SQ) { const int kb = r / 16, nb = r % 16; const float* w = INP(15) + (size_t)l * DM * DM;
                    tr_item64(w, DM, nb * 64, 64, kb * 64, INP(13) + l * 512, 512, INP(14) + l * 512, (bf16*)(wl + WO_OUT), DM, nb * 64, lane); continue; }
                r -= I_SQ;
                if (r < I_KV) { const int kb = r / 32, nb = r % 32; const float* w = INP(19) + (size_t)l * DM * 2048; const float* gn = INP(17) + l * DM;
                    tr_item64(w, 2048, nb * 64, 64, kb * 64, gn, 1 << 30, gn, (bf16*)(wl + WO_XKV), DM, nb * 64, lane); continue; }
                r -= I_KV;
                if (r < I_SQ) { const int kb = r / 16, nb = r % 16; const float* w = INP(20) + (size_t)l * DM * DM;
                    tr_item64(w, DM, nb * 64, 64, kb * 64, nullptr, 0, w, (bf16*)(wl + WO_XO), DM, nb * 64, lane); continue; }
                r -= I_SQ;
                { const float* w = INP(18) + (size_t)l * DM * DM; const float* gn = INP(16) + l * DM; bf16* WQ = (bf16*)(wl + WO_XQ);
                  f32x4 v[4][4];
#pragma unroll
                  for (int q = 0; q < 4; ++q)
#pragma unroll
                      for (int j = 0; j < 4; ++j) v[q][j] = *((const GAS f32x4*)(w + (size_t)(4 * r + q) * DM) + lane + 64 * j);
#pragma unroll
                  for (int q = 0; q < 4; ++q) { const float g = gn[4 * r + q] * XSCALE; GAS unsigned long long* o8 = (GAS unsigned long long*)(WQ + (size_t)(4 * r + q) * DM) + lane;
#pragma unroll
                      for (int j = 0; j < 4; ++j) { const f32x4 t = v[q][j] * g; o8[64 * j] = (unsigned long long)pk2(t.x, t.y) | ((unsigned long long)pk2(t.z, t.w) << 32); } } }
            } else {
                int r = it - W_ITEMS; const bool ismem = r >= X_ITEMS; if (ismem) r -= X_ITEMS;
                const float* src = INP(ismem ? 1 : 0) + (size_t)(4 * r) * DM; bf16* dst = (bf16*)(ws + (ismem ? WS_MEMB : WS_XB)) + (size_t)(4 * r) * DM; float* ssp = (float*)(ws + (ismem ? CTL_SSM : CTL_SS)) + 4 * r;
                f32x4 v[4][4]; float s[4];
#pragma unroll
                for (int q = 0; q < 4; ++q)
#pragma unroll
                    for (int j = 0; j < 4; ++j) v[q][j] = *((const GAS f32x4*)(src + (size_t)q * DM) + lane + 64 * j);
#pragma unroll
                for (int q = 0; q < 4; ++q) { s[q] = 0.f;
#pragma unroll
                    for (int j = 0; j < 4; ++j) s[q] += (v[q][j].x * v[q][j].x + v[q][j].y * v[q][j].y) + (v[q][j].z * v[q][j].z + v[q][j].w * v[q][j].w); }
#pragma unroll
                for (int q = 0; q < 4; ++q) { s[q] = wave_sum64(s[q]); GAS unsigned long long* o8 = (GAS unsigned long long*)(dst + (size_t)q * DM) + lane;
#pragma unroll
                    for (int j = 0; j < 4; ++j) o8[64 * j] = (unsigned long long)pk2(v[q][j].x, v[q][j].y) | ((unsigned long long)pk2(v[q][j].z, v[q][j].w) << 32);
                    if (lane == 0) ssp[q] = s[q]; }
            }
        }
        REP_SEAM(9);
    }
    SEAM(PH_PRO);

#pragma unroll 1
    for (int l = 0; l < NLAYER; ++l) {
        const int P = PH_L0 + l * PH_PER_LAYER;
#pragma unroll 1
        for (int f = 0; f < 2; ++f) {
            const int pu = P + (f ? 7 : 0), pd = pu + 1;
            if (IN(pu)) REP_LOOP(0) {
                unsigned char* ws = WSP(); unsigned char* wl = ws + WS_W + (size_t)l * W_LAYER;
                G_1024 g; S_up S; S.init(bx, ws + WS_XB, wl + (f ? WO_2A : WO_1A));
                pg8::EpiSwiGLU E{(bf16*)(ws + WS_R1 + R1_H), (float*)(ws + CTL_SS) + (size_t)(4 * l + (f ? 3 : 0)) * M};
                pg8::gemm_phase<pg8::EpiSwiGLU, decltype(S), decltype(g)>(ldsp + RING_OFF, g, S, E, TID());
                if (l == 0 && f == 0) {
#pragma unroll 1
                    for (int l2 = 0; l2 < NLAYER; ++l2) {
                        unsigned char* ws2 = WSP();
                        S_mkv S2; S2.init((bx + 128 - 64 * l2) % G, ws2 + WS_MEMB, ws2 + WS_W + (size_t)l2 * W_LAYER + WO_XKV);
                        pg8::EpiRowScale E2{(bf16*)(ws2 + WS_MKV) + (size_t)l2 * 2048 * 2048, (float*)(ws2 + CTL_SSM), 1.0f};
                        pg8::gemm_phase<pg8::EpiRowScale, decltype(S2), decltype(g)>(ldsp + RING_OFF, g, S2, E2, TID());
                    }
                }
                REP_SEAM(0);
            }
            SEAM(pu);
            if (IN(pd)) REP_LOOP(1) {
                unsigned char* ws = WSP(); unsigned char* wl = ws + WS_W + (size_t)l * W_LAYER; float* X = XPTR();
                G_down g; S_down S; S.init(bx, ws + WS_R1 + R1_H, wl + (f ? WO_2B : WO_1B));
                pg8::EpiResid<0> E{(l == 0 && f == 0) ? INP(0) : X, X, (bf16*)(ws + WS_XB), SHADOW(1) ? (float*)(ws + CTL_DUMMY) : (float*)(ws + CTL_SS) + (size_t)(4 * l + (f ? 4 : 1)) * M, nullptr, SHADOW(1) ? 0.f : 0.5f};
                pg8::gemm_phase<pg8::EpiResid<0>, decltype(S), decltype(g)>(ldsp + RING_OFF, g, S, E, TID());
                REP_SEAM(1);
            }
            SEAM(pd);
            if (f == 1) break;
            if (IN(P + 2)) REP_LOOP(2) {
                unsigned char* ws = WSP(); unsigned char* wl = ws + WS_W + (size_t)l * W_LAYER; unsigned char* R1 = ws + WS_R1;
                G_1024 g; S_win S; S.init(bx, ws + WS_XB, wl + WO_IN);
                pg8::EpiWin E{(bf16*)(R1 + R1_Y), (bf16*)(R1 + R1_KB), (bf16*)(R1 + R1_VB), (bf16*)(R1 + R1_UB), (float*)(R1 + R1_LOGF), (float*)(ws + CTL_SS) + (size_t)(4 * l + 1) * M, INP(8) + l * 8, QSCALE};
                pg8::gemm_phase<pg8::EpiWin, decltype(S), decltype(g)>(ldsp + RING_OFF, g, S, E, TID());
                REP_SEAM(2);
            }
            SEAM(P + 2);
            if (IN(P + 3)) REP_LOOP(3) {
                unsigned char* ws = WSP(); unsigned char* R1 = ws + WS_R1;
                char* shm = (char*)lds + RING_OFF;
                const int vcu = (G % 8 == 0) ? (bx % 8) * (G / 8) + bx / 8 : bx;
                const int bh = vcu >> 2, s4 = vcu & 3;
                attn_body::bf16* YB = (attn_body::bf16*)(R1 + R1_Y); const attn_body::bf16* KB = (const attn_body::bf16*)(R1 + R1_KB); const attn_body::bf16* VB = (const attn_body::bf16*)(R1 + R1_VB);
                float* ssa = SHADOW(3) ? (float*)(ws + CTL_DUMMY) : (float*)(ws + CTL_SSA) + (size_t)l * M;
                attn_body::bf16* OB = SHADOW(3) ? YB + 512 : YB;
                attn_body::scan_bias((const float*)(R1 + R1_LOGF), bh, shm, TID());
#pragma unroll 1
                for (int iu = 0; iu < 2; ++iu) attn_body::attn_unit<8>(bh >> 3, bh & 7, iu ? 7 - s4 : s4, YB, KB, VB, OB, ssa, shm, TID());
                __syncthreads();
                attn_body::conv_unit(bx, (const attn_body::bf16*)(R1 + R1_UB), INP(9) + (size_t)l * 31 * 512, INP(10) + l * 512, INP(11) + l * 512, INP(12) + l * 512, YB, shm, TID());
                REP_SEAM(3);
            }
            SEAM(P + 3);
            if (IN(P + 4)) REP_LOOP(4) {
                { unsigned char* ws = WSP(); unsigned char* wl = ws + WS_W + (size_t)l * W_LAYER; float* X = XPTR();
                  G_1024 g; S_sq S; S.init(bx, ws + WS_R1 + R1_Y, wl + WO_OUT);
                  pg8::EpiResid<8> E{X, X, (bf16*)(ws + WS_XB), SHADOW(4) ? (float*)(ws + CTL_DUMMY) : (float*)(ws + CTL_SS) + (size_t)(4 * l + 2) * M, (float*)(ws + CTL_SSA) + (size_t)l * M, SHADOW(4) ? 0.f : 1.0f};
                  pg8::gemm_phase<pg8::EpiResid<8>, decltype(S), decltype(g)>(ldsp + RING_OFF, g, S, E, TID()); }
                { unsigned char* ws = WSP(); unsigned char* wl = ws + WS_W + (size_t)l * W_LAYER;
                  G_qk g; S_qk S; S.init(bx, (bf16*)(ws + WS_MKV) + (size_t)l * 2048 * 2048, wl + WO_XQ);
                  pg8::EpiAux E{(bf16*)(ws + WS_R1 + R1_WQK), 1.0f};
                  pg8::gemm_phase<pg8::EpiAux, decltype(S), decltype(g)>(ldsp + RING_OFF, g, S, E, TID()); }
                { unsigned char* ws = WSP(); unsigned char* wl = ws + WS_W + (size_t)l * W_LAYER;
                  G_vo g; S_vo S; S.init((bx + 128) % G, wl + WO_XO, (bf16*)(ws + WS_MKV) + (size_t)l * 2048 * 2048);
                  pg8::EpiAux E{(bf16*)(ws + WS_R1 + R1_WVO), 1.0f};
                  pg8::gemm_phase<pg8::EpiAux, decltype(S), decltype(g)>(ldsp + RING_OFF, g, S, E, TID()); }
                REP_SEAM(4);
            }
            SEAM(P + 4);
            if (IN(P + 5)) REP_LOOP(5) {
                unsigned char* ws = WSP();
                G_1024 g; S_xb S; S.init(bx, ws + WS_XB, ws + WS_R1 + R1_WQK);
                pg8::EpiSoftmax E{(bf16*)(ws + WS_R1 + R1_XP), (float*)(ws + CTL_SS) + (size_t)(4 * l + 2) * M, (LAS float*)(ldsp + EPI_SCR_OFF)};
                pg8::gemm_phase<pg8::EpiSoftmax, decltype(S), decltype(g)>(ldsp + RING_OFF, g, S, E, TID());
                REP_SEAM(5);
            }
            SEAM(P + 5);
            if (IN(P + 6)) REP_LOOP(6) {
                unsigned char* ws = WSP(); float* X = XPTR();
                G_1024 g; S_xb S; S.init(bx, ws + WS_R1 + R1_XP, ws + WS_R1 + R1_WVO);
                pg8::EpiResid<0> E{X, X, (bf16*)(ws + WS_XB), SHADOW(6) ? (float*)(ws + CTL_DUMMY) : (float*)(ws + CTL_SS) + (size_t)(4 * l + 3) * M, nullptr, SHADOW(6) ? 0.f : 1.0f};
                pg8::gemm_phase<pg8::EpiResid<0>, decltype(S), decltype(g)>(ldsp + RING_OFF, g, S, E, TID());
                REP_SEAM(6);
            }
            SEAM(P + 6);
        }
    }
    for (int eb_ = 0; eb_ < PROBE_BARS; ++eb_) GRIDBAR();
    if (IN(PH_FINAL)) {
        unsigned char* ws = WSP(); float* X = XPTR(); const int tid = TID();
        const int lane = tid & 63, wave = __builtin_amdgcn_readfirstlane(tid >> 6);
        const int gw = bx * NWAVES + wave, NGW = G * NWAVES; const float* ssf = (float*)(ws + CTL_SS) + (size_t)8 * M; const float* gn = INP(25);
        f32x4 gv[4];
#pragma unroll
        for (int j = 0; j < 4; ++j) gv[j] = *((const GAS f32x4*)gn + lane + 64 * j);
        for (int m = gw; m < M; m += NGW) { GAS f32x4* xr = (GAS f32x4*)(X + (size_t)m * DM) + lane; const float rs = __builtin_amdgcn_rsqf(ssf[m] * (1.0f / 1024.0f) + 1e-6f);
#pragma unroll
            for (int j = 0; j < 4; ++j) xr[64 * j] = xr[64 * j] * rs * gv[j]; }
    }
#undef IN
#undef SEAM
}

static int g_grid = 0;
static bool mega_setup() {
    if (g_grid) return g_grid > 0;
    int dev = 0, cus = 0, per_cu = 0;
    if (hipGetDevice(&dev) != hipSuccess || hipDeviceGetAttribute(&cus, hipDeviceAttributeMultiprocessorCount, dev) != hipSuccess) { g_grid = -1; return false; }
    if (hipFuncSetAttribute((const void*)mega_fwd, hipFuncAttributeMaxDynamicSharedMemorySize, LDS_BYTES) != hipSuccess) { fprintf(stderr, "hipFuncSetAttribute failed\n"); g_grid = -1; return false; }
    if (hipOccupancyMaxActiveBlocksPerMultiprocessor(&per_cu, (const void*)mega_fwd, NWAVES * 64, LDS_BYTES) != hipSuccess || per_cu < 1) { fprintf(stderr, "occupancy query: %d blocks per CU\n", per_cu); (void)hipGetLastError(); g_grid = -1; return false; }
    g_grid = cus;
    if (g_grid != 256) { fprintf(stderr, "kernel_launch: %d CUs; the phase program is laid out for exactly 256: nothing launched\n", g_grid); g_grid = -1; return false; }
    return true;
}
static void mega_launch(void* const* d_in, void* d_out, void* d_ws, hipStream_t stream, int lo, int hi, int li) {
    Args a{};
    for (int i = 0; i < 26; ++i) a.in[i] = (const float*)d_in[i];
    a.out = (float*)d_out; a.ws = (unsigned char*)d_ws; a.ph_lo = lo; a.ph_hi = hi; a.li = li;
    hipLaunchKernelGGL(mega_fwd, dim3(g_grid), dim3(NWAVES * 64), LDS_BYTES, stream, a);
}
extern "C" void kernel_launch(void* const* d_in, const int* in_sizes, int n_in, void* d_out, int out_size, void* d_ws, size_t ws_size, hipStream_t stream) {
    if (!mega_setup()) return;
    if (ws_size < WS_END) { fprintf(stderr, "kernel_launch: workspace too small (%zu < %zu)\n", ws_size, (size_t)WS_END); return; }
    (void)hipMemsetAsync((char*)d_ws + WS_CTL, 0, CTL_ZERO_BYTES, stream);
    mega_launch(d_in, d_out, d_ws, stream, 0, PH_COUNT, 0);
}
```

Before: 1.991 ms.

## Replace row sum-of-squares atomics with partial slots, bf16 residual stream, LDS conv weights

New measurement: 1.906 ms. 1.04x faster.

```diff
diff --git a/kernel.hip b/kernel.hip
--- a/kernel.hip
+++ b/kernel.hip
@@ -113,7 +113,13 @@
             }
         }
         if constexpr (ALIGN_EPI) { if (wr == 0) PG8_BAR; }
-        E(acc, cur, wr, wc, fr, fq);
+        { int fr_ = fr, fq_ = fq; asm volatile("" : "+v"(fr_), "+v"(fq_));
+#if defined(PROBE_NOEPI) && PROBE_NOEPI
+        if (!E.shadow_skip) E(acc, cur, wr, wc, fr_, fq_);
+#else
+        E(acc, cur, wr, wc, fr_, fq_);
+#endif
+        }
         if (!has_next) break;
 #pragma unroll
         for (int a = 0; a < 2; ++a)
@@ -175,12 +181,18 @@
 __device__ __forceinline__ void store8(bf16_t* p, const f32x4 v0, const f32x4 v1) {
     u32x4 w; w.x = cvt_pk_bf16(v0[0], v0[1]); w.y = cvt_pk_bf16(v0[2], v0[3]); w.z = cvt_pk_bf16(v1[0], v1[1]); w.w = cvt_pk_bf16(v1[2], v1[3]); *(u32x4*)p = w;
 }
+__device__ __forceinline__ float ss_sum16(const float* ssp, int row) {
+    const f32x4* p = (const f32x4*)(ssp + (size_t)row * 16); const f32x4 a = p[0], b = p[1], c = p[2], d = p[3];
+    return (((a[0] + a[1]) + (a[2] + a[3])) + ((b[0] + b[1]) + (b[2] + b[3]))) + (((c[0] + c[1]) + (c[2] + c[3])) + ((d[0] + d[1]) + (d[2] + d[3])));
+}
+__device__ __forceinline__ float rs_row(const float* ssp, int row) { return __builtin_amdgcn_rsqf(ss_sum16(ssp, row) * (1.0f / 1024.0f) + RMS_EPS); }
 __device__ __forceinline__ float sigmoidf_fast(float z) { return __builtin_amdgcn_rcpf(1.0f + __builtin_amdgcn_exp2f(-z * LOG2E)); }
 __device__ __forceinline__ f32x4 sig4(f32x4 z) { f32x4 r; r[0] = sigmoidf_fast(z[0]); r[1] = sigmoidf_fast(z[1]); r[2] = sigmoidf_fast(z[2]); r[3] = sigmoidf_fast(z[3]); return r; }
 
 struct EpiSwiGLU {
     static constexpr bool PERM = true; static constexpr int MIDK = 0;
     bf16_t* H; const float* ss; static constexpr int ldh = 2816;
+    bool shadow_skip = false;
     __device__ __forceinline__ void midk(f32x4 (&)[2][2][4][2], const Unit&, int, int, int, int) const {}
     __device__ __forceinline__ void operator()(f32x4 (&acc)[2][2][4][2], const Unit& u, int wr, int wc, int fr, int fq) const {
         const int row0 = u.pm * BM + wr * 64 + fr, col0 = u.pn * HALF + wc * 32 + 8 * fq;
@@ -189,7 +201,7 @@
 #pragma unroll
             for (int m = 0; m < 4; ++m) {
                 const int row = row0 + ai * HALF + m * 16;
-                const float rs = __builtin_amdgcn_rsqf(ss[row] * (1.0f / 1024.0f) + RMS_EPS);
+                const float rs = rs_row(ss, row);
                 const f32x4 g0 = acc[ai][0][m][0] * rs, g1 = acc[ai][0][m][1] * rs, u0 = acc[ai][1][m][0] * rs, u1 = acc[ai][1][m][1] * rs;
                 store8(H + (size_t)row * ldh + col0, g0 * sig4(g0) * u0, g1 * sig4(g1) * u1);
             }
@@ -200,13 +212,15 @@
 struct EpiResid {
     static constexpr bool PERM = true; static constexpr int MIDK = MIDK_;
     const float* xin; float* xout; bf16_t* xb; float* ssn; const float* ssa; float alpha;
+    bool shadow_skip = false;
     __device__ __forceinline__ void midk(f32x4 (&acc)[2][2][4][2], const Unit& u, int wr, int wc, int fr, int fq) const {
         const int row0 = u.pm * BM + wr * 64 + fr;
 #pragma unroll
         for (int ai = 0; ai < 2; ++ai)
 #pragma unroll
             for (int m = 0; m < 4; ++m) {
-                const float rs = __builtin_amdgcn_rsqf(ssa[row0 + ai * HALF + m * 16] * (1.0f / 512.0f) + RMS_EPS);
+                const f32x4* pa = (const f32x4*)(ssa + (size_t)(row0 + ai * HALF + m * 16) * 8); const f32x4 sa = pa[0], sb = pa[1];
+                const float rs = __builtin_amdgcn_rsqf((((sa[0] + sa[1]) + (sa[2] + sa[3])) + ((sb[0] + sb[1]) + (sb[2] + sb[3]))) * (1.0f / 512.0f) + RMS_EPS);
 #pragma unroll
                 for (int bj = 0; bj < 2; ++bj)
 #pragma unroll
@@ -223,14 +237,18 @@
 #pragma unroll
                 for (int bj = 0; bj < 2; ++bj) {
                     const size_t off = (size_t)row * 1024 + col0 + bj * HALF;
-                    const f32x4 r0 = *(const f32x4*)(xin + off), r1 = *(const f32x4*)(xin + off + 4);
+                    f32x4 r0, r1;
+                    if (xin) { r0 = *(const f32x4*)(xin + off); r1 = *(const f32x4*)(xin + off + 4); }
+                    else { const u32x4 w = *(const u32x4*)(xb + off);
+                        r0 = (f32x4){__uint_as_float(w.x << 16), __uint_as_float(w.x & 0xffff0000u), __uint_as_float(w.y << 16), __uint_as_float(w.y & 0xffff0000u)};
+                        r1 = (f32x4){__uint_as_float(w.z << 16), __uint_as_float(w.z & 0xffff0000u), __uint_as_float(w.w << 16), __uint_as_float(w.w & 0xffff0000u)}; }
                     const f32x4 v0 = r0 + acc[ai][bj][m][0] * alpha, v1 = r1 + acc[ai][bj][m][1] * alpha;
-                    *(f32x4*)(xout + off) = v0; *(f32x4*)(xout + off + 4) = v1;
-                    store8(xb + off, v0, v1);
+                    if (xout) { *(f32x4*)(xout + off) = v0; *(f32x4*)(xout + off + 4) = v1; }
+                    else store8(xb + off, v0, v1);
                     q += (v0[0] * v0[0] + v0[1] * v0[1]) + (v0[2] * v0[2] + v0[3] * v0[3]) + (v1[0] * v1[0] + v1[1] * v1[1]) + (v1[2] * v1[2] + v1[3] * v1[3]);
                 }
                 q += swz_xor<16>(q); q = sum_x32(q);
-                if (fq == 0) atomicAdd(ssn + row, q);
+                if (fq == 0) ssn[(size_t)row * 16 + u.pn * 4 + wc] = q;
             }
     }
 };
@@ -238,6 +256,7 @@
 struct EpiWin {
     static constexpr bool PERM = true; static constexpr int MIDK = 0;
     bf16_t *Y, *KB, *VB, *UB; float* LOGFT; const float* ss; const float* bfp; float qscale;
+    bool shadow_skip = false;
     __device__ __forceinline__ void midk(f32x4 (&)[2][2][4][2], const Unit&, int, int, int, int) const {}
     __device__ __forceinline__ void operator()(f32x4 (&acc)[2][2][4][2], const Unit& u, int wr, int wc, int fr, int fq) const {
         const int row0 = u.pm * BM + wr * 64 + fr, cw = wc * 32 + 8 * fq; const int pn = u.pn;
@@ -246,7 +265,7 @@
 #pragma unroll
             for (int m = 0; m < 4; ++m) {
                 const int row = row0 + ai * HALF + m * 16;
-                const float rs = __builtin_amdgcn_rsqf(ss[row] * (1.0f / 1024.0f) + RMS_EPS);
+                const float rs = rs_row(ss, row);
                 if (pn < 6) {
                     bf16_t* base; int ld; float sc = rs;
                     if (pn < 2) { base = Y + pn * BM; ld = 1024; sc = rs * qscale; } else if (pn < 4) { base = KB + (pn - 2) * BM; ld = 512; } else { base = VB + (pn - 4) * BM; ld = 512; }
@@ -274,6 +293,7 @@
 struct EpiRowScale {
     static constexpr bool PERM = true; static constexpr int MIDK = 0;
     bf16_t* O; const float* ssr; float scale; static constexpr int ldc = 2048;
+    bool shadow_skip = false;
     __device__ __forceinline__ void midk(f32x4 (&)[2][2][4][2], const Unit&, int, int, int, int) const {}
     __device__ __forceinline__ void operator()(f32x4 (&acc)[2][2][4][2], const Unit& u, int wr, int wc, int fr, int fq) const {
         const int row0 = u.pm * BM + wr * 64 + fr, col0 = u.pn * BM + wc * 32 + 8 * fq;
@@ -292,6 +312,7 @@
 struct EpiAux {
     static constexpr bool PERM = true; static constexpr int MIDK = 0;
     bf16_t* O; float scale; static constexpr int ldc = 1024;
+    bool shadow_skip = false;
     __device__ __forceinline__ void midk(f32x4 (&)[2][2][4][2], const Unit&, int, int, int, int) const {}
     __device__ __forceinline__ void operator()(f32x4 (&acc)[2][2][4][2], const Unit& u, int wr, int wc, int fr, int fq) const {
         bf16_t* base = O + u.aux + (size_t)(wr * 64 + fr) * ldc + wc * 32 + 8 * fq;
@@ -307,24 +328,25 @@
 struct EpiSoftmax {
     static constexpr bool PERM = true; static constexpr int MIDK = 0;
     bf16_t* XP; const float* ss; PG8_LAS float* scr;
+    bool shadow_skip = false;
     __device__ __forceinline__ void midk(f32x4 (&)[2][2][4][2], const Unit&, int, int, int, int) const {}
     __device__ __forceinline__ void operator()(f32x4 (&acc)[2][2][4][2], const Unit& u, int wr, int wc, int fr, int fq) const {
-        const int row0 = u.pm * BM + wr * 64 + fr, col0 = u.pn * BM + wc * 32 + 8 * fq;
+        const int col0 = u.pn * BM + wc * 32 + 8 * fq;
         PG8_LAS float* TM = scr; PG8_LAS float* TS = scr + 1024;
-        float rs[2][4];
+        const float* ssr = ss + (size_t)(u.pm * BM + wr * 64 + fr) * 16;
 #pragma unroll
         for (int ai = 0; ai < 2; ++ai)
 #pragma unroll
             for (int m = 0; m < 4; ++m) {
                 const int rl = ai * HALF + wr * 64 + m * 16 + fr;
-                rs[ai][m] = __builtin_amdgcn_rsqf(ss[u.pm * BM + rl] * (1.0f / 1024.0f) + RMS_EPS);
+                const float rs = rs_row(ssr, ai * HALF + m * 16);
                 float v = -3.0e38f;
 #pragma unroll
                 for (int bj = 0; bj < 2; ++bj)
 #pragma unroll
-                    for (int n = 0; n < 2; ++n) { const f32x4 x = acc[ai][bj][m][n]; v = fmaxf(v, fmaxf(fmaxf(x[0], x[1]), fmaxf(x[2], x[3]))); }
+                    for (int n = 0; n < 2; ++n) { const f32x4 x = acc[ai][bj][m][n] * rs; acc[ai][bj][m][n] = x; v = fmaxf(v, fmaxf(fmaxf(x[0], x[1]), fmaxf(x[2], x[3]))); }
                 v = fmaxf(v, swz_xor<16>(v)); v = max_x32(v);
-                if (fq == 0) TM[rl * 4 + wc] = v * rs[ai][m];
+                if (fq == 0) TM[rl * 4 + wc] = v;
             }
         asm volatile("s_waitcnt lgkmcnt(0)" ::: "memory"); __builtin_amdgcn_s_barrier(); asm volatile("" ::: "memory");
 #pragma unroll
@@ -338,13 +360,14 @@
 #pragma unroll
                 for (int bj = 0; bj < 2; ++bj)
 #pragma unroll
-                    for (int n = 0; n < 2; ++n) { f32x4 x = acc[ai][bj][m][n] * rs[ai][m] - mrow;
+                    for (int n = 0; n < 2; ++n) { f32x4 x = acc[ai][bj][m][n] - mrow;
                         x[0] = __builtin_amdgcn_exp2f(x[0]); x[1] = __builtin_amdgcn_exp2f(x[1]); x[2] = __builtin_amdgcn_exp2f(x[2]); x[3] = __builtin_amdgcn_exp2f(x[3]);
                         acc[ai][bj][m][n] = x; s += (x[0] + x[1]) + (x[2] + x[3]); }
                 s += swz_xor<16>(s); s = sum_x32(s);
                 if (fq == 0) TS[rl * 4 + wc] = s;
             }
         asm volatile("s_waitcnt lgkmcnt(0)" ::: "memory"); __builtin_amdgcn_s_barrier(); asm volatile("" ::: "memory");
+        bf16_t* xp = XP + (size_t)(u.pm * BM + wr * 64 + fr) * 1024 + col0;
 #pragma unroll
         for (int ai = 0; ai < 2; ++ai)
 #pragma unroll
@@ -353,7 +376,7 @@
                 const f32x4 t = *(const PG8_LAS f32x4*)(TS + rl * 4);
                 const float inv = __builtin_amdgcn_rcpf((t[0] + t[1]) + (t[2] + t[3]));
 #pragma unroll
-                for (int bj = 0; bj < 2; ++bj) store8(XP + (size_t)(u.pm * BM + rl) * 1024 + col0 + bj * HALF, acc[ai][bj][m][0] * inv, acc[ai][bj][m][1] * inv);
+                for (int bj = 0; bj < 2; ++bj) store8(xp + (size_t)(ai * HALF + m * 16) * 1024 + bj * HALF, acc[ai][bj][m][0] * inv, acc[ai][bj][m][1] * inv);
             }
     }
 };
@@ -449,7 +472,7 @@
   *(ATT_LAS f32x4_t*)(cb+4*tid)=o4;
   asm volatile("s_waitcnt lgkmcnt(0)\n\ts_barrier":::"memory");
 }
-template<int THRL> __device__ __forceinline__ void attn_unit(int b,int h,int qb,const bf16*Q,const bf16*K,const bf16*V,bf16*O,float*ssa,char*shm,const int tid){
+template<int THRL> __device__ __forceinline__ void attn_unit(int b,int h,int qb,const bf16*Q,const bf16*K,const bf16*V,bf16*O,float*ssa  ,char*shm,const int tid){
   const int lane=tid&63,r32=lane&31,hi=lane>>5; const int wid=__builtin_amdgcn_readfirstlane(tid>>6);
   const long rowbase=(long)b*SEQ; const int q0=qb*QB;
   const bf16*Qw=Q+(rowbase+q0+wid*QBLK)*QP+h*D;
@@ -577,7 +600,7 @@
   #pragma unroll
   for(int r=0;r<16;++r)rli[r]=__builtin_amdgcn_rcpf(wsf[32+crow(r,hi)]);
   bf16*Ow=O+(rowbase+q0+wid*QBLK)*QP+h*D;
-  float*ssw=ssa+rowbase+q0+wid*QBLK;
+  float*ssw=ssa+(rowbase+q0+wid*QBLK)*8+h;
   { bf16*stg=(bf16*)(shm+LDS_OST)+wid*2048;
     #pragma unroll
     for(int r=0;r<16;++r){const int orow=crow(r,hi);
@@ -590,7 +613,7 @@
       #pragma unroll
       for(int e=0;e<4;++e){const float lo=__uint_as_float(v[e]<<16),hi2=__uint_as_float(v[e]&0xffff0000u); q+=lo*lo+hi2*hi2;}
       q+=swz_xor<1>(q);q+=swz_xor<2>(q);q+=swz_xor<4>(q);
-      if(ch==0)atomicAdd(ssw+row,q);} }
+      if(ch==0)ssw[row*8]=q;} }
   asm volatile("s_waitcnt lgkmcnt(0)\n\ts_barrier":::"memory");
   #undef DMA_K
   #undef DMA_V
@@ -603,29 +626,40 @@
 #undef SBAR
 #undef WAIT_BAR
 
-constexpr int CONV_W=31, CONV_C=512, CONV_TOK=64, CONV_ROWS=CONV_TOK+CONV_W-1;
+constexpr int CONV_W=31, CONV_C=512, CONV_TOK=32, CONV_ROWS=CONV_TOK+CONV_W-1, CONV_LDS_W=0, CONV_LDS_U=CONV_W*CONV_C*4;
 __device__ __forceinline__ float wsum64(float v){ return wave_sum64(v); }
-__device__ __forceinline__ void conv_unit(int unit,const bf16*UB,const float*cw,const float*cbias,const float*lng,const float*lnb,bf16*Y,char*shm,const int tid){
+__device__ __forceinline__ void conv_stage_w(const float*cw,char*shm,const int tid){
+  ATT_LAS u32x4*LW=(ATT_LAS u32x4*)(shm+CONV_LDS_W); const u32x4*src=(const u32x4*)cw;
+  u32x4 v[8];
+  #pragma unroll
+  for(int i=0;i<8;++i){const int idx=tid+i*512; v[i]=(idx<CONV_W*CONV_C/4)?src[idx]:(u32x4){0u,0u,0u,0u};}
+  #pragma unroll
+  for(int i=0;i<8;++i){const int idx=tid+i*512; if(idx<CONV_W*CONV_C/4)LW[idx]=v[i];}
+  __syncthreads();
+}
+__device__ __forceinline__ void conv_unit(int unit,const bf16*UB,const float*cbias,const float*lng,const float*lnb,bf16*Y,char*shm,const int tid){
   const int lane=tid&63,wid=tid>>6;
-  const int b=unit>>5,t0=(unit&31)*CONV_TOK;
-  ATT_LAS u32x4*L=(ATT_LAS u32x4*)shm;
-  for(int idx=tid;idx<CONV_ROWS*64;idx+=512){
-    const int row=idx>>6,ch=idx&63,t=t0-(CONV_W-1)+row;
-    u32x4 v=(u32x4){0u,0u,0u,0u};
-    if(t>=0)v=*(const u32x4*)(UB+((size_t)b*SEQ+t)*CONV_C+ch*8);
-    L[idx]=v;
-  }
+  const int b=unit>>6,t0=(unit&63)*CONV_TOK;
+  ATT_LAS u32x4*L=(ATT_LAS u32x4*)(shm+CONV_LDS_U);
+  const ATT_LAS f32x4_t*LW=(const ATT_LAS f32x4_t*)(shm+CONV_LDS_W);
+  { u32x4 v[8];
+    #pragma unroll
+    for(int i=0;i<8;++i){const int idx=tid+i*512,row=idx>>6,ch=idx&63,t=t0-(CONV_W-1)+row;
+      v[i]=(u32x4){0u,0u,0u,0u};
+      if(idx<CONV_ROWS*64&&t>=0)v[i]=*(const u32x4*)(UB+((size_t)b*SEQ+t)*CONV_C+ch*8);}
+    #pragma unroll
+    for(int i=0;i<8;++i){const int idx=tid+i*512; if(idx<CONV_ROWS*64)L[idx]=v[i];} }
   __syncthreads();
-  float acc[8][8];
+  float acc[4][8];
   { const f32x4_t b0=*(const f32x4_t*)(cbias+8*lane),b1=*(const f32x4_t*)(cbias+8*lane+4);
     #pragma unroll
-    for(int tt=0;tt<8;++tt){acc[tt][0]=b0[0];acc[tt][1]=b0[1];acc[tt][2]=b0[2];acc[tt][3]=b0[3];acc[tt][4]=b1[0];acc[tt][5]=b1[1];acc[tt][6]=b1[2];acc[tt][7]=b1[3];} }
-  #pragma unroll 1
+    for(int tt=0;tt<4;++tt){acc[tt][0]=b0[0];acc[tt][1]=b0[1];acc[tt][2]=b0[2];acc[tt][3]=b0[3];acc[tt][4]=b1[0];acc[tt][5]=b1[1];acc[tt][6]=b1[2];acc[tt][7]=b1[3];} }
+  #pragma unroll 4
   for(int j=0;j<CONV_W;++j){
-    const f32x4_t w0=*(const f32x4_t*)(cw+j*CONV_C+8*lane),w1=*(const f32x4_t*)(cw+j*CONV_C+8*lane+4);
+    const f32x4_t w0=LW[j*128+2*lane],w1=LW[j*128+2*lane+1];
     #pragma unroll
-    for(int tt=0;tt<8;++tt){
-      const u32x4 u=L[(wid*8+tt+j)*64+lane];
+    for(int tt=0;tt<4;++tt){
+      const u32x4 u=L[(wid*4+tt+j)*64+lane];
       acc[tt][0]+=w0[0]*__uint_as_float(u[0]<<16); acc[tt][1]+=w0[1]*__uint_as_float(u[0]&0xffff0000u);
       acc[tt][2]+=w0[2]*__uint_as_float(u[1]<<16); acc[tt][3]+=w0[3]*__uint_as_float(u[1]&0xffff0000u);
       acc[tt][4]+=w1[0]*__uint_as_float(u[2]<<16); acc[tt][5]+=w1[1]*__uint_as_float(u[2]&0xffff0000u);
@@ -634,23 +668,33 @@
   }
   const f32x4_t g0=*(const f32x4_t*)(lng+8*lane),g1=*(const f32x4_t*)(lng+8*lane+4),e0=*(const f32x4_t*)(lnb+8*lane),e1=*(const f32x4_t*)(lnb+8*lane+4);
   const float gg[8]={g0[0],g0[1],g0[2],g0[3],g1[0],g1[1],g1[2],g1[3]},bb[8]={e0[0],e0[1],e0[2],e0[3],e1[0],e1[1],e1[2],e1[3]};
-  #pragma unroll
-  for(int tt=0;tt<8;++tt){
-    float s=0.f;
+  float mu[4],rstd[4],r2[4];
+  #pragma unroll
+  for(int tt=0;tt<4;++tt){ float s=0.f;
     #pragma unroll
     for(int e=0;e<8;++e)s+=acc[tt][e];
-    const float mu=wsum64(s)*(1.0f/CONV_C);
-    float q=0.f;
+    mu[tt]=s; }
+  #pragma unroll
+  for(int tt=0;tt<4;++tt)mu[tt]=wsum64(mu[tt])*(1.0f/CONV_C);
+  #pragma unroll
+  for(int tt=0;tt<4;++tt){ float q=0.f;
     #pragma unroll
-    for(int e=0;e<8;++e){acc[tt][e]-=mu;q+=acc[tt][e]*acc[tt][e];}
-    const float rstd=__builtin_amdgcn_rsqf(wsum64(q)*(1.0f/CONV_C)+1e-6f);
-    float q2=0.f;
+    for(int e=0;e<8;++e){acc[tt][e]-=mu[tt];q+=acc[tt][e]*acc[tt][e];}
+    rstd[tt]=q; }
+  #pragma unroll
+  for(int tt=0;tt<4;++tt)rstd[tt]=__builtin_amdgcn_rsqf(wsum64(rstd[tt])*(1.0f/CONV_C)+1e-6f);
+  #pragma unroll
+  for(int tt=0;tt<4;++tt){ float q2=0.f;
     #pragma unroll
-    for(int e=0;e<8;++e){float y=acc[tt][e]*rstd*gg[e]+bb[e]; y=y*__builtin_amdgcn_rcpf(1.0f+__builtin_amdgcn_exp2f(-y*1.4426950408889634f)); acc[tt][e]=y;q2+=y*y;}
-    const float r2=__builtin_amdgcn_rsqf(wsum64(q2)*(1.0f/CONV_C)+1e-6f);
-    u32x4 w;
-    w[0]=cvtpk_s(acc[tt][0]*r2,acc[tt][1]*r2);w[1]=cvtpk_s(acc[tt][2]*r2,acc[tt][3]*r2);w[2]=cvtpk_s(acc[tt][4]*r2,acc[tt][5]*r2);w[3]=cvtpk_s(acc[tt][6]*r2,acc[tt][7]*r2);
-    *(u32x4*)(Y+((size_t)b*SEQ+t0+wid*8+tt)*QP+CONV_C+8*lane)=w;
+    for(int e=0;e<8;++e){float y=acc[tt][e]*rstd[tt]*gg[e]+bb[e]; y=y*__builtin_amdgcn_rcpf(1.0f+__builtin_amdgcn_exp2f(-y*1.4426950408889634f)); acc[tt][e]=y;q2+=y*y;}
+    r2[tt]=q2; }
+  #pragma unroll
+  for(int tt=0;tt<4;++tt)r2[tt]=__builtin_amdgcn_rsqf(wsum64(r2[tt])*(1.0f/CONV_C)+1e-6f);
+  #pragma unroll
+  for(int tt=0;tt<4;++tt){
+    u32x4 w; const float r=r2[tt];
+    w[0]=cvtpk_s(acc[tt][0]*r,acc[tt][1]*r);w[1]=cvtpk_s(acc[tt][2]*r,acc[tt][3]*r);w[2]=cvtpk_s(acc[tt][4]*r,acc[tt][5]*r);w[3]=cvtpk_s(acc[tt][6]*r,acc[tt][7]*r);
+    *(u32x4*)(Y+((size_t)b*SEQ+t0+wid*4+tt)*QP+CONV_C+8*lane)=w;
   }
   __syncthreads();
 }
@@ -658,7 +702,7 @@
 constexpr int NWAVES = 8;
 constexpr int M = 16384, DM = 1024, DFF = 2816, SEQ = 2048, NBATCH = 8, NMEMROWS = 2048, NLAYER = 2;
 constexpr size_t MiB = 1u << 20;
-constexpr size_t WS_CTL = 0, CTL_ZERO_BYTES = 2 * MiB;
+constexpr size_t WS_CTL = 0, CTL_ZERO_BYTES = 256 * 1024;
 constexpr size_t WS_W = 2 * MiB;
 constexpr size_t W_LAYER = 97 * MiB / 2;
 constexpr size_t WO_1A = 0, WO_1B = 11 * MiB, WO_IN = WO_1B + 11 * MiB / 2, WO_OUT = WO_IN + 11 * MiB / 2, WO_XQ = WO_OUT + 2 * MiB, WO_XKV = WO_XQ + 2 * MiB, WO_XO = WO_XKV + 4 * MiB,
@@ -671,11 +715,11 @@
 constexpr size_t R1_H = 0;
 constexpr size_t R1_Y = 0, R1_KB = 32 * MiB, R1_VB = 48 * MiB, R1_UB = 64 * MiB, R1_LOGF = 80 * MiB;
 constexpr size_t R1_XP = 0, R1_WQK = 64 * MiB, R1_WVO = 80 * MiB;
-constexpr size_t WS_END = 248 * MiB;
+constexpr size_t WS_SSP = 99 * MiB;
+constexpr size_t WS_DUMMY = 248 * MiB, WS_SSA = 249 * MiB;
+constexpr size_t WS_END = 250 * MiB;
 constexpr int CW_BAR = 4096;
-constexpr size_t CTL_SS = 256 * 1024;
-constexpr size_t CTL_SSA = CTL_SS + 9 * (size_t)M * 4, CTL_SSM = CTL_SSA + 2 * (size_t)M * 4;
-static_assert(CTL_SSM + 2048 * 4 <= CTL_ZERO_BYTES, "ctl map");
+constexpr size_t CTL_SSM = 256 * 1024;
 constexpr int RING_OFF = 0, RING_BYTES = 131072;
 constexpr int EPI_SCR_OFF = RING_BYTES;
 constexpr int LDSCTL_OFF = RING_BYTES + 8192, MISC_OFF = LDSCTL_OFF + 320;
@@ -818,11 +862,16 @@
 #ifndef PROBE_BARS
 #define PROBE_BARS 0
 #endif
+#ifndef PROBE_NOATT
+#define PROBE_NOATT 0
+#endif
+#ifndef PROBE_NOCONV
+#define PROBE_NOCONV 0
+#endif
 #define NREP(k) (((PROBE_MASK >> (k)) & 1) ? (PROBE_REPS + 1) : 1)
 #define REP_LOOP(k) _Pragma("unroll 1") for (int rep_ = 0; rep_ < NREP(k); ++rep_)
 #define SHADOW(k) (NREP(k) > 1 && rep_ + 1 < NREP(k))
 #define REP_SEAM(k) do { if (SHADOW(k)) GRIDBAR(); } while (0)
-constexpr size_t CTL_DUMMY = 1 * MiB;
 
 __global__ void __launch_bounds__(NWAVES * 64, 2) mega_fwd(Args args) {
     extern __shared__ __attribute__((aligned(16))) unsigned char lds[];
@@ -892,7 +941,7 @@
                       for (int j = 0; j < 4; ++j) { const f32x4 t = v[q][j] * g; o8[64 * j] = (unsigned long long)pk2(t.x, t.y) | ((unsigned long long)pk2(t.z, t.w) << 32); } } }
             } else {
                 int r = it - W_ITEMS; const bool ismem = r >= X_ITEMS; if (ismem) r -= X_ITEMS;
-                const float* src = INP(ismem ? 1 : 0) + (size_t)(4 * r) * DM; bf16* dst = (bf16*)(ws + (ismem ? WS_MEMB : WS_XB)) + (size_t)(4 * r) * DM; float* ssp = (float*)(ws + (ismem ? CTL_SSM : CTL_SS)) + 4 * r;
+                const float* src = INP(ismem ? 1 : 0) + (size_t)(4 * r) * DM; bf16* dst = (bf16*)(ws + (ismem ? WS_MEMB : WS_XB)) + (size_t)(4 * r) * DM; float* ssp = ismem ? (float*)(ws + CTL_SSM) + 4 * r : (float*)(ws + WS_SSP) + (size_t)(4 * r) * 16;
                 f32x4 v[4][4]; float s[4];
 #pragma unroll
                 for (int q = 0; q < 4; ++q)
@@ -906,7 +955,7 @@
                 for (int q = 0; q < 4; ++q) { s[q] = wave_sum64(s[q]); GAS unsigned long long* o8 = (GAS unsigned long long*)(dst + (size_t)q * DM) + lane;
 #pragma unroll
                     for (int j = 0; j < 4; ++j) o8[64 * j] = (unsigned long long)pk2(v[q][j].x, v[q][j].y) | ((unsigned long long)pk2(v[q][j].z, v[q][j].w) << 32);
-                    if (lane == 0) ssp[q] = s[q]; }
+                    if (ismem) { if (lane == 0) ssp[q] = s[q]; } else if (lane < 16) ssp[q * 16 + lane] = (lane == 0) ? s[q] : 0.f; }
             }
         }
         REP_SEAM(9);
@@ -922,7 +971,7 @@
             if (IN(pu)) REP_LOOP(0) {
                 unsigned char* ws = WSP(); unsigned char* wl = ws + WS_W + (size_t)l * W_LAYER;
                 G_1024 g; S_up S; S.init(bx, ws + WS_XB, wl + (f ? WO_2A : WO_1A));
-                pg8::EpiSwiGLU E{(bf16*)(ws + WS_R1 + R1_H), (float*)(ws + CTL_SS) + (size_t)(4 * l + (f ? 3 : 0)) * M};
+                pg8::EpiSwiGLU E{(bf16*)(ws + WS_R1 + R1_H), (float*)(ws + WS_SSP)};
                 pg8::gemm_phase<pg8::EpiSwiGLU, decltype(S), decltype(g)>(ldsp + RING_OFF, g, S, E, TID());
                 if (l == 0 && f == 0) {
 #pragma unroll 1
@@ -939,7 +988,8 @@
             if (IN(pd)) REP_LOOP(1) {
                 unsigned char* ws = WSP(); unsigned char* wl = ws + WS_W + (size_t)l * W_LAYER; float* X = XPTR();
                 G_down g; S_down S; S.init(bx, ws + WS_R1 + R1_H, wl + (f ? WO_2B : WO_1B));
-                pg8::EpiResid<0> E{(l == 0 && f == 0) ? INP(0) : X, X, (bf16*)(ws + WS_XB), SHADOW(1) ? (float*)(ws + CTL_DUMMY) : (float*)(ws + CTL_SS) + (size_t)(4 * l + (f ? 4 : 1)) * M, nullptr, SHADOW(1) ? 0.f : 0.5f};
+                pg8::EpiResid<0> E{(l == 0 && f == 0) ? INP(0) : (const float*)nullptr, (l == NLAYER - 1 && f == 1 && !SHADOW(1)) ? X : (float*)nullptr, (bf16*)(ws + WS_XB), SHADOW(1) ? (float*)(ws + WS_DUMMY) : (float*)(ws + WS_SSP), nullptr, SHADOW(1) ? 0.f : 0.5f};
+                E.shadow_skip = SHADOW(1);
                 pg8::gemm_phase<pg8::EpiResid<0>, decltype(S), decltype(g)>(ldsp + RING_OFF, g, S, E, TID());
                 REP_SEAM(1);
             }
@@ -948,7 +998,7 @@
             if (IN(P + 2)) REP_LOOP(2) {
                 unsigned char* ws = WSP(); unsigned char* wl = ws + WS_W + (size_t)l * W_LAYER; unsigned char* R1 = ws + WS_R1;
                 G_1024 g; S_win S; S.init(bx, ws + WS_XB, wl + WO_IN);
-                pg8::EpiWin E{(bf16*)(R1 + R1_Y), (bf16*)(R1 + R1_KB), (bf16*)(R1 + R1_VB), (bf16*)(R1 + R1_UB), (float*)(R1 + R1_LOGF), (float*)(ws + CTL_SS) + (size_t)(4 * l + 1) * M, INP(8) + l * 8, QSCALE};
+                pg8::EpiWin E{(bf16*)(R1 + R1_Y), (bf16*)(R1 + R1_KB), (bf16*)(R1 + R1_VB), (bf16*)(R1 + R1_UB), (float*)(R1 + R1_LOGF), (float*)(ws + WS_SSP), INP(8) + l * 8, QSCALE};
                 pg8::gemm_phase<pg8::EpiWin, decltype(S), decltype(g)>(ldsp + RING_OFF, g, S, E, TID());
                 REP_SEAM(2);
             }
@@ -959,20 +1009,26 @@
                 const int vcu = (G % 8 == 0) ? (bx % 8) * (G / 8) + bx / 8 : bx;
                 const int bh = vcu >> 2, s4 = vcu & 3;
                 attn_body::bf16* YB = (attn_body::bf16*)(R1 + R1_Y); const attn_body::bf16* KB = (const attn_body::bf16*)(R1 + R1_KB); const attn_body::bf16* VB = (const attn_body::bf16*)(R1 + R1_VB);
-                float* ssa = SHADOW(3) ? (float*)(ws + CTL_DUMMY) : (float*)(ws + CTL_SSA) + (size_t)l * M;
+                float* ssa = SHADOW(3) ? (float*)(ws + WS_DUMMY) : (float*)(ws + WS_SSA);
                 attn_body::bf16* OB = SHADOW(3) ? YB + 512 : YB;
+                if (!(SHADOW(3) && PROBE_NOATT)) {
                 attn_body::scan_bias((const float*)(R1 + R1_LOGF), bh, shm, TID());
 #pragma unroll 1
                 for (int iu = 0; iu < 2; ++iu) attn_body::attn_unit<8>(bh >> 3, bh & 7, iu ? 7 - s4 : s4, YB, KB, VB, OB, ssa, shm, TID());
                 __syncthreads();
-                attn_body::conv_unit(bx, (const attn_body::bf16*)(R1 + R1_UB), INP(9) + (size_t)l * 31 * 512, INP(10) + l * 512, INP(11) + l * 512, INP(12) + l * 512, YB, shm, TID());
+                }
+                if (!(SHADOW(3) && PROBE_NOCONV)) {
+                    attn_body::conv_stage_w(INP(9) + (size_t)l * 31 * 512, shm, TID());
+#pragma unroll 1
+                    for (int iu = 0; iu < 2; ++iu) attn_body::conv_unit(2 * bx + iu, (const attn_body::bf16*)(R1 + R1_UB), INP(10) + l * 512, INP(11) + l * 512, INP(12) + l * 512, YB, shm, TID());
+                }
                 REP_SEAM(3);
             }
             SEAM(P + 3);
             if (IN(P + 4)) REP_LOOP(4) {
                 { unsigned char* ws = WSP(); unsigned char* wl = ws + WS_W + (size_t)l * W_LAYER; float* X = XPTR();
                   G_1024 g; S_sq S; S.init(bx, ws + WS_R1 + R1_Y, wl + WO_OUT);
-                  pg8::EpiResid<8> E{X, X, (bf16*)(ws + WS_XB), SHADOW(4) ? (float*)(ws + CTL_DUMMY) : (float*)(ws + CTL_SS) + (size_t)(4 * l + 2) * M, (float*)(ws + CTL_SSA) + (size_t)l * M, SHADOW(4) ? 0.f : 1.0f};
+                  pg8::EpiResid<8> E{nullptr, nullptr, (bf16*)(ws + WS_XB), SHADOW(4) ? (float*)(ws + WS_DUMMY) : (float*)(ws + WS_SSP), (float*)(ws + WS_SSA), SHADOW(4) ? 0.f : 1.0f};
                   pg8::gemm_phase<pg8::EpiResid<8>, decltype(S), decltype(g)>(ldsp + RING_OFF, g, S, E, TID()); }
                 { unsigned char* ws = WSP(); unsigned char* wl = ws + WS_W + (size_t)l * W_LAYER;
                   G_qk g; S_qk S; S.init(bx, (bf16*)(ws + WS_MKV) + (size_t)l * 2048 * 2048, wl + WO_XQ);
@@ -988,7 +1044,8 @@
             if (IN(P + 5)) REP_LOOP(5) {
                 unsigned char* ws = WSP();
                 G_1024 g; S_xb S; S.init(bx, ws + WS_XB, ws + WS_R1 + R1_WQK);
-                pg8::EpiSoftmax E{(bf16*)(ws + WS_R1 + R1_XP), (float*)(ws + CTL_SS) + (size_t)(4 * l + 2) * M, (LAS float*)(ldsp + EPI_SCR_OFF)};
+                pg8::EpiSoftmax E{(bf16*)(ws + WS_R1 + R1_XP), (float*)(ws + WS_SSP), (LAS float*)(ldsp + EPI_SCR_OFF)};
+                E.shadow_skip = SHADOW(5);
                 pg8::gemm_phase<pg8::EpiSoftmax, decltype(S), decltype(g)>(ldsp + RING_OFF, g, S, E, TID());
                 REP_SEAM(5);
             }
@@ -996,7 +1053,8 @@
             if (IN(P + 6)) REP_LOOP(6) {
                 unsigned char* ws = WSP(); float* X = XPTR();
                 G_1024 g; S_xb S; S.init(bx, ws + WS_R1 + R1_XP, ws + WS_R1 + R1_WVO);
-                pg8::EpiResid<0> E{X, X, (bf16*)(ws + WS_XB), SHADOW(6) ? (float*)(ws + CTL_DUMMY) : (float*)(ws + CTL_SS) + (size_t)(4 * l + 3) * M, nullptr, SHADOW(6) ? 0.f : 1.0f};
+                pg8::EpiResid<0> E{nullptr, nullptr, (bf16*)(ws + WS_XB), SHADOW(6) ? (float*)(ws + WS_DUMMY) : (float*)(ws + WS_SSP), nullptr, SHADOW(6) ? 0.f : 1.0f};
+                E.shadow_skip = SHADOW(6);
                 pg8::gemm_phase<pg8::EpiResid<0>, decltype(S), decltype(g)>(ldsp + RING_OFF, g, S, E, TID());
                 REP_SEAM(6);
             }
@@ -1007,11 +1065,11 @@
     if (IN(PH_FINAL)) {
         unsigned char* ws = WSP(); float* X = XPTR(); const int tid = TID();
         const int lane = tid & 63, wave = __builtin_amdgcn_readfirstlane(tid >> 6);
-        const int gw = bx * NWAVES + wave, NGW = G * NWAVES; const float* ssf = (float*)(ws + CTL_SS) + (size_t)8 * M; const float* gn = INP(25);
+        const int gw = bx * NWAVES + wave, NGW = G * NWAVES; const float* ssf = (float*)(ws + WS_SSP); const float* gn = INP(25);
         f32x4 gv[4];
 #pragma unroll
         for (int j = 0; j < 4; ++j) gv[j] = *((const GAS f32x4*)gn + lane + 64 * j);
-        for (int m = gw; m < M; m += NGW) { GAS f32x4* xr = (GAS f32x4*)(X + (size_t)m * DM) + lane; const float rs = __builtin_amdgcn_rsqf(ssf[m] * (1.0f / 1024.0f) + 1e-6f);
+        for (int m = gw; m < M; m += NGW) { GAS f32x4* xr = (GAS f32x4*)(X + (size_t)m * DM) + lane; const float rs = pg8::rs_row(ssf, m);
 #pragma unroll
             for (int j = 0; j < 4; ++j) xr[64 * j] = xr[64 * j] * rs * gv[j]; }
     }
```
